# Optimization experiments

Hardware: AMD Instinct MI355X
Metric: run time of the kernel (lower is better)

Reference implementation:

```python
"""One inference step of a hybrid diffusion / flow-matching backbone (DEPTH = 4 interleaved layers).

Layer i uses token mixer (i mod 3): 0 = bidirectional S5 diagonal SSM (+GLU),
1 = chunked gMLP spatial gating, 2 = short gated convolution. Each mixer is followed
by a squared-ReLU MLP. Every sub-layer is pre-RMSNorm with adaLN shift/scale/gate from
SiLU(cond) through a per-layer linear map. Latent tokens are modulated by c (per request)
and context tokens by the learned c_ctx. Context tokens read only context tokens. Latent
S5 scans start from the final context scan state of the same direction. Conv and chunk-MLP
mixers treat context and latent as separate sequences.

Inputs:
  x_prompt      (BATCH, SEQ, D_MODEL)            context tokens of new requests (group i)
  x_sample      (DEC_BATCH, DEC_SEQ, D_MODEL)    noisy latent grid tokens (group ii)
  state_ssm_re  (DEC_BATCH, N_SSM_LAYERS, 2, SSM_GROUPS, SSM_STATE)  cached final context
  state_ssm_im  (same)                            S5 states (real / imag), dir 0 = fwd, 1 = bwd
  c             (DEC_BATCH, D_MODEL)             conditioning vectors of group (ii)
  c_ctx         (D_MODEL,)                       learned context modulation vector
  ... weights.
Outputs (tuple):
  y_prompt      (BATCH, SEQ, D_MODEL)
  y_sample      (DEC_BATCH, DEC_SEQ, D_MODEL)
  new_state_re  (BATCH, N_SSM_LAYERS, 2, SSM_GROUPS, SSM_STATE)
  new_state_im  (BATCH, N_SSM_LAYERS, 2, SSM_GROUPS, SSM_STATE)
"""
import math
import jax, jax.numpy as jnp
from jax import lax

D_MODEL = 1024
BATCH = 32
SEQ = 256
DEPTH = 4
DEC_BATCH = 4
DEC_SEQ = 1024

GRID_W = 64
N_MIXERS = 3
N_SSM_LAYERS = (DEPTH + 2) // 3
N_GMLP_LAYERS = (DEPTH + 1) // 3
N_CONV_LAYERS = DEPTH // 3

SSM_WIDTH = D_MODEL
SSM_GROUP = 16
SSM_GROUPS = SSM_WIDTH // SSM_GROUP
SSM_STATE = 64
N_DIR = 2
DT_MIN = 1e-3
DT_MAX = 1e-1

GMLP_WIDTH = 2 * D_MODEL
GMLP_CHUNK = 128
GMLP_GROUP_DIM = 128
GMLP_GROUPS = GMLP_WIDTH // GMLP_GROUP_DIM

CONV_WIDTH = 3
FFN_HIDDEN = 4 * D_MODEL
N_MOD = 6
EPS = 1e-6


def rms_norm(x, g):
    xf = x.astype(jnp.float32)
    y = xf * lax.rsqrt(jnp.mean(xf * xf, axis=-1, keepdims=True) + EPS)
    return (y * g.astype(jnp.float32)).astype(x.dtype)


def layer_norm_plain(x):
    xf = x.astype(jnp.float32)
    mu = jnp.mean(xf, axis=-1, keepdims=True)
    xc = xf - mu
    return (xc * lax.rsqrt(jnp.mean(xc * xc, axis=-1, keepdims=True) + EPS)).astype(x.dtype)


def adaln(cond, w, b):
    m = jax.nn.silu(cond) @ w + b
    return jnp.split(m[:, None, :], N_MOD, axis=-1)


def modulate(h, shift, scale):
    return h * (1.0 + scale) + shift


def grid_pos_embed(n_tokens):
    rows = n_tokens // GRID_W
    t = jnp.arange(rows * GRID_W)
    r = (t // GRID_W).astype(jnp.float32)
    col = (t % GRID_W).astype(jnp.float32)
    quarter = D_MODEL // 4
    freq = 1.0 / (10000.0 ** (jnp.arange(quarter, dtype=jnp.float32) / quarter))
    ar = r[:, None] * freq
    ac = col[:, None] * freq
    return jnp.concatenate([jnp.sin(ar), jnp.cos(ar), jnp.sin(ac), jnp.cos(ac)], axis=-1)


def cmul(ar, ai, br, bi):
    return ar * br - ai * bi, ar * bi + ai * br


def _scan_combine(e1, e2):
    a1r, a1i, b1r, b1i = e1
    a2r, a2i, b2r, b2i = e2
    ar, ai = cmul(a2r, a2i, a1r, a1i)
    br, bi = cmul(a2r, a2i, b1r, b1i)
    return ar, ai, br + b2r, bi + b2i


def zoh(lam_re, lam_im, log_dt, b_re, b_im):
    dt = jnp.exp(log_dt.astype(jnp.float32))[..., None]
    lr = lam_re.astype(jnp.float32)
    li = lam_im.astype(jnp.float32)
    mag = jnp.exp(lr * dt)
    ab_re = mag * jnp.cos(li * dt)
    ab_im = mag * jnp.sin(li * dt)
    den = lr * lr + li * li
    nr, ni = cmul(ab_re - 1.0, ab_im, lr, -li)
    f_re, f_im = nr / den, ni / den
    bb_re, bb_im = cmul(f_re[..., None], f_im[..., None], b_re.astype(jnp.float32), b_im.astype(jnp.float32))
    return ab_re, ab_im, bb_re, bb_im


def ssm_mixer(h, w_in, lam_re, lam_im, log_dt, b_re, b_im, c_re, c_im, d_skip, w_out, h0_re, h0_im):
    """Bidirectional S5 over positions. h (B,L,D). h0 (B,2,G,N) or None (zero start).
    Returns output (B,L,D) and per-direction state sequences (B,L,G,N) re/im."""
    bsz, length, _ = h.shape
    u = (h @ w_in).astype(jnp.float32)
    ug = u.reshape(bsz, length, SSM_GROUPS, SSM_GROUP)
    ab_re, ab_im, bb_re, bb_im = zoh(lam_re, lam_im, log_dt, b_re, b_im)
    bu_re = jnp.einsum('blgp,kgnp->kblgn', ug, bb_re)
    bu_im = jnp.einsum('blgp,kgnp->kblgn', ug, bb_im)
    y = d_skip.astype(jnp.float32) * u
    states = []
    for k, rev in ((0, False), (1, True)):
        a_re = jnp.broadcast_to(ab_re[k][None, None], bu_re[k].shape)
        a_im = jnp.broadcast_to(ab_im[k][None, None], bu_im[k].shape)
        acr, aci, sr, si = lax.associative_scan(_scan_combine, (a_re, a_im, bu_re[k], bu_im[k]), reverse=rev, axis=1)
        if h0_re is not None:
            pr, pim = cmul(acr, aci, h0_re[:, k][:, None].astype(jnp.float32), h0_im[:, k][:, None].astype(jnp.float32))
            sr, si = sr + pr, si + pim
        yk = (jnp.einsum('blgn,gpn->blgp', sr, c_re[k].astype(jnp.float32))
              - jnp.einsum('blgn,gpn->blgp', si, c_im[k].astype(jnp.float32)))
        y = y + yk.reshape(bsz, length, SSM_WIDTH)
        states.append((sr, si))
    z = jax.nn.gelu(y.astype(h.dtype))
    a, g = jnp.split(z @ w_out, 2, axis=-1)
    return a * jax.nn.sigmoid(g), states[0], states[1]


def gmlp_mixer(h, w_in, w_s, b_s, w_out):
    bsz, length, _ = h.shape
    z = jax.nn.gelu(h @ w_in)
    u, v = jnp.split(z, 2, axis=-1)
    v = layer_norm_plain(v)
    vc = v.reshape(bsz, length // GMLP_CHUNK, GMLP_CHUNK, GMLP_GROUPS, GMLP_GROUP_DIM)
    s = jnp.einsum('gpq,bcqgd->bcpgd', w_s, vc) + b_s.T[None, None, :, :, None]
    return (u * s.reshape(bsz, length, GMLP_WIDTH)) @ w_out


def conv_mixer(h, w_in, conv_w, w_out):
    gb, gc, xh = jnp.split(h @ w_in, 3, axis=-1)
    y = lax.conv_general_dilated(gc * xh, conv_w[:, None, :], window_strides=(1,),
                                 padding=((CONV_WIDTH // 2, CONV_WIDTH // 2),),
                                 dimension_numbers=('NWC', 'WIO', 'NWC'),
                                 feature_group_count=D_MODEL)
    return (gb * y) @ w_out


def sqrelu_ffn(h, w1, w2):
    return jnp.square(jax.nn.relu(h @ w1)) @ w2


def setup_inputs(seed: int = 0) -> dict:
    key = jax.random.key(seed)
    ks = jax.random.split(key, 32)
    f32 = jnp.float32

    def nrm(k, shape, scale):
        return jax.random.normal(k, shape, f32) * scale

    n_idx = jnp.arange(SSM_STATE, dtype=f32)
    ssm_shape = (N_SSM_LAYERS, N_DIR, SSM_GROUPS, SSM_STATE)
    return {
        "x_prompt": nrm(ks[0], (BATCH, SEQ, D_MODEL), 1.0),
        "x_sample": nrm(ks[1], (DEC_BATCH, DEC_SEQ, D_MODEL), 1.0),
        "state_ssm_re": nrm(ks[2], (DEC_BATCH, N_SSM_LAYERS, N_DIR, SSM_GROUPS, SSM_STATE), 0.05),
        "state_ssm_im": nrm(ks[3], (DEC_BATCH, N_SSM_LAYERS, N_DIR, SSM_GROUPS, SSM_STATE), 0.05),
        "c": nrm(ks[4], (DEC_BATCH, D_MODEL), 1.0),
        "c_ctx": nrm(ks[5], (D_MODEL,), 1.0),
        "w_mod": nrm(ks[6], (DEPTH, D_MODEL, N_MOD * D_MODEL), 0.5 * D_MODEL ** -0.5),
        "b_mod": nrm(ks[7], (DEPTH, N_MOD * D_MODEL), 0.01),
        "g_mix": 1.0 + nrm(ks[8], (DEPTH, D_MODEL), 0.02),
        "g_ffn": 1.0 + nrm(ks[9], (DEPTH, D_MODEL), 0.02),
        "ffn_w1": nrm(ks[10], (DEPTH, D_MODEL, FFN_HIDDEN), D_MODEL ** -0.5),
        "ffn_w2": nrm(ks[11], (DEPTH, FFN_HIDDEN, D_MODEL), FFN_HIDDEN ** -0.5),
        "ssm_w_in": nrm(ks[12], (N_SSM_LAYERS, D_MODEL, SSM_WIDTH), D_MODEL ** -0.5),
        "ssm_lam_re": -0.5 + nrm(ks[13], ssm_shape, 0.01),
        "ssm_lam_im": math.pi * n_idx + nrm(ks[14], ssm_shape, 0.01),
        "ssm_log_dt": jax.random.uniform(ks[15], (N_SSM_LAYERS, N_DIR, SSM_GROUPS), f32,
                                         minval=math.log(DT_MIN), maxval=math.log(DT_MAX)),
        "ssm_b_re": nrm(ks[16], ssm_shape + (SSM_GROUP,), (2.0 * SSM_GROUP) ** -0.5),
        "ssm_b_im": nrm(ks[17], ssm_shape + (SSM_GROUP,), (2.0 * SSM_GROUP) ** -0.5),
        "ssm_c_re": nrm(ks[18], (N_SSM_LAYERS, N_DIR, SSM_GROUPS, SSM_GROUP, SSM_STATE), (2.0 * SSM_STATE) ** -0.5),
        "ssm_c_im": nrm(ks[19], (N_SSM_LAYERS, N_DIR, SSM_GROUPS, SSM_GROUP, SSM_STATE), (2.0 * SSM_STATE) ** -0.5),
        "ssm_d": nrm(ks[20], (N_SSM_LAYERS, SSM_WIDTH), 1.0),
        "ssm_w_out": nrm(ks[21], (N_SSM_LAYERS, SSM_WIDTH, 2 * D_MODEL), SSM_WIDTH ** -0.5),
        "gmlp_w_in": nrm(ks[22], (N_GMLP_LAYERS, D_MODEL, 2 * GMLP_WIDTH), D_MODEL ** -0.5),
        "gmlp_w_s": nrm(ks[23], (N_GMLP_LAYERS, GMLP_GROUPS, GMLP_CHUNK, GMLP_CHUNK), GMLP_CHUNK ** -0.5),
        "gmlp_b_s": 1.0 + nrm(ks[24], (N_GMLP_LAYERS, GMLP_GROUPS, GMLP_CHUNK), 0.02),
        "gmlp_w_out": nrm(ks[25], (N_GMLP_LAYERS, GMLP_WIDTH, D_MODEL), GMLP_WIDTH ** -0.5),
        "conv_w_in": nrm(ks[26], (N_CONV_LAYERS, D_MODEL, 3 * D_MODEL), D_MODEL ** -0.5),
        "conv_w": nrm(ks[27], (N_CONV_LAYERS, CONV_WIDTH, D_MODEL), CONV_WIDTH ** -0.5),
        "conv_w_out": nrm(ks[28], (N_CONV_LAYERS, D_MODEL, D_MODEL), D_MODEL ** -0.5),
        "g_final": 1.0 + nrm(ks[29], (D_MODEL,), 0.02),
    }


def reference(x_prompt, x_sample, state_ssm_re, state_ssm_im, c, c_ctx, w_mod, b_mod, g_mix, g_ffn,
              ffn_w1, ffn_w2, ssm_w_in, ssm_lam_re, ssm_lam_im, ssm_log_dt, ssm_b_re, ssm_b_im,
              ssm_c_re, ssm_c_im, ssm_d, ssm_w_out, gmlp_w_in, gmlp_w_s, gmlp_b_s, gmlp_w_out,
              conv_w_in, conv_w, conv_w_out, g_final):
    xp = x_prompt
    n_lat = x_sample.shape[1]
    xs = x_sample + grid_pos_embed(n_lat).astype(x_sample.dtype)[None]
    cond_p = c_ctx[None, :]
    new_re, new_im = [], []
    for i in range(DEPTH):
        kind, j = i % N_MIXERS, i // N_MIXERS
        mp = adaln(cond_p, w_mod[i], b_mod[i])
        ms = adaln(c, w_mod[i], b_mod[i])
        hp = modulate(rms_norm(xp, g_mix[i]), mp[0], mp[1])
        hs = modulate(rms_norm(xs, g_mix[i]), ms[0], ms[1])
        if kind == 0:
            sp = (ssm_w_in[j], ssm_lam_re[j], ssm_lam_im[j], ssm_log_dt[j], ssm_b_re[j], ssm_b_im[j],
                  ssm_c_re[j], ssm_c_im[j], ssm_d[j], ssm_w_out[j])
            op, (fr, fi), (br, bi) = ssm_mixer(hp, *sp, None, None)
            os_, _, _ = ssm_mixer(hs, *sp, state_ssm_re[:, j], state_ssm_im[:, j])
            new_re.append(jnp.stack([fr[:, -1], br[:, 0]], axis=1))
            new_im.append(jnp.stack([fi[:, -1], bi[:, 0]], axis=1))
        elif kind == 1:
            op = gmlp_mixer(hp, gmlp_w_in[j], gmlp_w_s[j], gmlp_b_s[j], gmlp_w_out[j])
            os_ = gmlp_mixer(hs, gmlp_w_in[j], gmlp_w_s[j], gmlp_b_s[j], gmlp_w_out[j])
        else:
            op = conv_mixer(hp, conv_w_in[j], conv_w[j], conv_w_out[j])
            os_ = conv_mixer(hs, conv_w_in[j], conv_w[j], conv_w_out[j])
        xp = xp + mp[2] * op.astype(xp.dtype)
        xs = xs + ms[2] * os_.astype(xs.dtype)
        xp = xp + mp[5] * sqrelu_ffn(modulate(rms_norm(xp, g_ffn[i]), mp[3], mp[4]), ffn_w1[i], ffn_w2[i])
        xs = xs + ms[5] * sqrelu_ffn(modulate(rms_norm(xs, g_ffn[i]), ms[3], ms[4]), ffn_w1[i], ffn_w2[i])
    y_prompt = rms_norm(xp, g_final)
    y_sample = rms_norm(xs, g_final)
    return (y_prompt, y_sample, jnp.stack(new_re, axis=1), jnp.stack(new_im, axis=1))
```

## Files before the change

### kernel.hip

```cpp
#include <hip/hip_runtime.h>
#include <cstdio>
#include <cstdint>
#include <hip/hip_cooperative_groups.h>
namespace mk {
namespace cg = cooperative_groups;
#define LAS __attribute__((address_space(3)))
#define GAS __attribute__((address_space(1)))
typedef unsigned short bf16_t;
typedef short bf16x8 __attribute__((ext_vector_type(8)));
typedef short s16x4 __attribute__((ext_vector_type(4)));
typedef float f32x4 __attribute__((ext_vector_type(4)));
typedef float f32x2 __attribute__((ext_vector_type(2)));
typedef unsigned u32x4 __attribute__((ext_vector_type(4)));
typedef unsigned u32x2 __attribute__((ext_vector_type(2)));

constexpr int D = 1024, M = 12288, MP = 8192, FF = 4096, NCH = 768;
constexpr float EPS = 1e-6f;
constexpr int BM = 256, BK = 64, HALF = 128, HTB = HALF * BK * 2, STAGE_BYTES = 8 * HTB, NXCD = 8, WGM = 8;

typedef __bf16 bf16x2_t __attribute__((ext_vector_type(2)));
__device__ __forceinline__ unsigned cvt_pk_bf16(float lo, float hi) { const f32x2 v = {lo, hi}; const bf16x2_t b = __builtin_convertvector(v, bf16x2_t); return __builtin_bit_cast(unsigned, b); }
__device__ __forceinline__ unsigned f2bf(float f) { unsigned u = __builtin_bit_cast(unsigned, f); return (u + 0x7fffu + ((u >> 16) & 1u)) >> 16; }
__device__ __forceinline__ float bf_lo(unsigned w) { return __uint_as_float(w << 16); }
__device__ __forceinline__ float bf_hi(unsigned w) { return __uint_as_float(w & 0xffff0000u); }
__device__ __forceinline__ float rcp_f(float x) { return __builtin_amdgcn_rcpf(x); }
__device__ __forceinline__ float rsq_f(float x) { return __builtin_amdgcn_rsqf(x); }
__device__ __forceinline__ float gelu_tanh(float x) {
    const float t = x * x * (0.044715f * -2.0f * 0.7978845608028654f * 1.4426950408889634f) + (-2.0f * 0.7978845608028654f * 1.4426950408889634f);
    return x * rcp_f(1.0f + __builtin_amdgcn_exp2f(x * t));
}
__device__ __forceinline__ float sigmoid_f(float x) { return rcp_f(1.0f + __builtin_amdgcn_exp2f(x * -1.4426950408889634f)); }
__device__ __forceinline__ int lane_id() { return (int)__builtin_amdgcn_mbcnt_hi(~0u, __builtin_amdgcn_mbcnt_lo(~0u, 0u)); }
__device__ __forceinline__ int cond_of_pm(int pm) { return pm < 32 ? 0 : 1 + ((pm - 32) >> 2); }
__device__ __forceinline__ int cond_of_row(int row) { return row < MP ? 0 : 1 + ((row - MP) >> 10); }

__host__ __device__ __forceinline__ int lds_byte(int r, int c) { const int st = (r >> 4) * 2 + (c >> 5), rr = r & 15, cc = c & 31, ob = rr * 64 + cc * 2; return st * 1024 + (ob ^ (((ob >> 9) & 1) << 5)); }
__host__ __device__ __forceinline__ void stage_rc(int b, int& R, int& C) { const int st = b / 1024, sb = b % 1024, swz = sb ^ (((sb >> 9) & 1) << 5); R = (st >> 1) * 16 + swz / 64; C = (st & 1) * 32 + (swz % 64) / 2; }
__host__ __device__ __forceinline__ int perm32(int rho) { const int n = rho >> 4, i = rho & 15; return 8 * (i >> 2) + 4 * n + (i & 3); }

struct Unit { int pm, pn; };
struct Gemm { const GAS char* A; const GAS char* Bt; int K; int lda; int ldb; size_t kstepA, hstepA, tstepA; int mode; };
struct ARowMajor { static __device__ __forceinline__ unsigned voff(int R, int C, int lda) { return (unsigned)(R * lda + C) * 2u; } };
struct AGroupChunk { static __device__ __forceinline__ unsigned voff(int R, int C, int) { return (unsigned)((((C >> 4) * NCH + (R >> 4)) * 256) + (R & 15) * 16 + (C & 15)) * 2u; } };
__device__ inline Gemm gemm_rowmajor(const GAS void* A, int lda, const GAS void* Bt, int ldb, int K) {
    Gemm g; g.A = (const GAS char*)A; g.Bt = (const GAS char*)Bt; g.K = K; g.lda = lda; g.ldb = ldb; g.kstepA = BK * 2; g.hstepA = (size_t)HALF * lda * 2; g.tstepA = 2 * g.hstepA; g.mode = 0; return g; }
__device__ inline Gemm gemm_groupchunk(const GAS void* A, const GAS void* Bt, int ldb, int K) {
    Gemm g; g.A = (const GAS char*)A; g.Bt = (const GAS char*)Bt; g.K = K; g.lda = 0; g.ldb = ldb; g.kstepA = (size_t)4 * NCH * 256 * 2; g.hstepA = 8 * 256 * 2; g.tstepA = 16 * 256 * 2; g.mode = 0; return g; }

struct StaticOrder {
    int nM, nN, nwg, G, c;
    __host__ __device__ void init(int M_, int N_, int G_, int c_) { nM = M_ / BM; nN = N_ / BM; nwg = nM * nN; G = G_; c = c_; }
    __host__ __device__ bool next(int i, Unit& u) const {
        const long L = (long)i * G + c; if (L >= nwg) return false;
        int wgid = (int)L; { const int q = nwg / NXCD, r = nwg % NXCD, xcd = wgid % NXCD, off = wgid / NXCD; wgid = (xcd < r ? xcd * (q + 1) : r * (q + 1) + (xcd - r) * q) + off; }
        const int nig = WGM * nN, gid = wgid / nig, fm = gid * WGM, gsz = (nM - fm) < WGM ? (nM - fm) : WGM;
        u.pm = fm + ((wgid % nig) % gsz); u.pn = (wgid % nig) / gsz; return true;
    }
};
struct SsmOrder {
    int G, c;
    __host__ __device__ bool next(int i, Unit& u) const { const int L = i * G + c; if (L >= 192) return false; u.pm = L; u.pn = L / 3; return true; }
};

template <class Epi, class AL, class Sched>
__device__ __forceinline__ void gemm_phase(LAS unsigned char* lds, const Gemm g, const Sched& S, const Epi& E, int wave_) {
    int tid = wave_ * 64 + lane_id(); asm volatile("" : "+v"(tid));
    const int wid = __builtin_amdgcn_readfirstlane(tid >> 6), lane = tid & 63, wr = wid >> 2, wc = wid & 3, fr = lane & 15, fq = lane >> 4;
    const int K = g.K, nt = K / BK;
    unsigned voffA[2], voffB[2];
#pragma unroll
    for (int i = 0; i < 2; ++i) { int R, C; stage_rc(tid * 16 + i * 8192, R, C); const int Rb = Epi::PERM ? ((R & ~31) + perm32(R & 31)) : R;
        voffA[i] = AL::voff(R, C, g.lda); voffB[i] = (unsigned)(Rb * g.ldb + C) * 2u; }
    const size_t kstepA = g.kstepA, hstepA = g.hstepA, tstepA = g.tstepA;
    const size_t kstepB = (size_t)(BK * 2), hstepB = (size_t)HALF * g.ldb * 2, tstepB = 2 * hstepB;
    const unsigned ldsw = (unsigned)wid * 1024u;
    const int aoff = lds_byte(wr * 64 + fr, fq * 8), boff = lds_byte(wc * 32 + fr, fq * 8);
#define PG8_SA(b, h) (((b) * 2 + (h)) * HTB)
#define PG8_SB(b, h) ((4 + (b) * 2 + (h)) * HTB)
#define PG8_STAGE(bufoff, gbase, voff) do { _Pragma("unroll") for (int _i = 0; _i < 2; ++_i) \
        __builtin_amdgcn_global_load_lds((const GAS unsigned*)((const GAS char*)(gbase) + (voff)[_i]), (LAS unsigned*)(lds + (bufoff) + ldsw + _i * 8192), 16, 0, 0); } while (0)
#define PG8_LDA(dst, b, h) do { _Pragma("unroll") for (int m = 0; m < 4; ++m) _Pragma("unroll") for (int k = 0; k < 2; ++k) dst[m][k] = *(const LAS bf16x8*)(lds + PG8_SA(b, h) + aoff + m * 2048 + k * 1024); } while (0)
#define PG8_LDB(dst, b, h) do { _Pragma("unroll") for (int n = 0; n < 2; ++n) _Pragma("unroll") for (int k = 0; k < 2; ++k) dst[n][k] = *(const LAS bf16x8*)(lds + PG8_SB(b, h) + boff + n * 2048 + k * 1024); } while (0)
#define PG8_MMA(ai, bj, At, Bt) do { __builtin_amdgcn_s_setprio(1); _Pragma("unroll") for (int m = 0; m < 4; ++m) _Pragma("unroll") for (int n = 0; n < 2; ++n) _Pragma("unroll") for (int k = 0; k < 2; ++k) \
        acc[ai][bj][m][n] = __builtin_amdgcn_mfma_f32_16x16x32_bf16(Bt[n][k], At[m][k], acc[ai][bj][m][n], 0, 0, 0); __builtin_amdgcn_s_setprio(0); } while (0)
#define PG8_WAIT_V(n) asm volatile("s_waitcnt vmcnt(" #n ")" ::: "memory")
#define PG8_WAIT_L(n) asm volatile("s_waitcnt lgkmcnt(" #n ")" ::: "memory")
#define PG8_BAR __builtin_amdgcn_s_barrier()
#define PG8_SCHED __builtin_amdgcn_sched_barrier(0)
    Unit cur, nxt; int ui = 0;
    if (!S.next(0, cur)) return;
    f32x4 acc[2][2][4][2];
#pragma unroll
    for (int a = 0; a < 2; ++a)
#pragma unroll
        for (int b = 0; b < 2; ++b)
#pragma unroll
            for (int m = 0; m < 4; ++m)
#pragma unroll
                for (int n = 0; n < 2; ++n) acc[a][b][m][n] = (f32x4){0.f, 0.f, 0.f, 0.f};
    bf16x8 At[4][2], B0[2][2], B1[2][2];
    const GAS char* cA = g.A + (size_t)cur.pm * tstepA; const GAS char* cB = g.Bt + (size_t)cur.pn * tstepB;
    PG8_STAGE(PG8_SB(0, 0), cB, voffB); PG8_STAGE(PG8_SB(0, 1), cB + hstepB, voffB); PG8_STAGE(PG8_SA(0, 0), cA, voffA); PG8_STAGE(PG8_SA(0, 1), cA + hstepA, voffA);
    if (wr == 1) PG8_BAR;
    PG8_WAIT_V(2); PG8_BAR;
    PG8_STAGE(PG8_SB(1, 0), cB + kstepB, voffB); PG8_STAGE(PG8_SA(1, 0), cA + kstepA, voffA); PG8_STAGE(PG8_SB(1, 1), cB + hstepB + kstepB, voffB);
    PG8_WAIT_V(6); PG8_BAR;
    for (;;) {
        const bool has_next = S.next(ui + 1, nxt);
        const GAS char* nA = has_next ? g.A + (size_t)nxt.pm * tstepA : cA; const GAS char* nB = has_next ? g.Bt + (size_t)nxt.pn * tstepB : cB;
        for (int t = 0; t < nt; t += 2) {
            const bool last = (t == nt - 2);
            const GAS char* a1 = cA + (size_t)(t + 1) * kstepA;
            const GAS char* a2 = last ? nA : cA + (size_t)(t + 2) * kstepA; const GAS char* b2 = last ? nB : cB + (size_t)(t + 2) * kstepB;
            const GAS char* a3 = a2 + kstepA; const GAS char* b3 = b2 + kstepB;
            PG8_LDB(B0, 0, 0); PG8_LDB(B1, 0, 1); PG8_SCHED; PG8_LDA(At, 0, 0); PG8_STAGE(PG8_SA(1, 1), a1 + hstepA, voffA);
            PG8_WAIT_V(8); PG8_WAIT_L(0); PG8_BAR; PG8_MMA(0, 0, At, B0); PG8_MMA(0, 1, At, B1); PG8_BAR; PG8_SCHED;
            PG8_LDA(At, 0, 1); PG8_STAGE(PG8_SB(0, 0), b2, voffB); PG8_STAGE(PG8_SB(0, 1), b2 + hstepB, voffB); PG8_STAGE(PG8_SA(0, 0), a2, voffA);
            PG8_WAIT_V(8); PG8_WAIT_L(0); PG8_BAR; PG8_MMA(1, 0, At, B0); PG8_MMA(1, 1, At, B1); PG8_BAR; PG8_SCHED;
            PG8_LDB(B0, 1, 0); PG8_LDB(B1, 1, 1); PG8_SCHED; PG8_LDA(At, 1, 0); PG8_STAGE(PG8_SA(0, 1), a2 + hstepA, voffA);
            PG8_WAIT_V(8); PG8_WAIT_L(0); PG8_BAR; PG8_MMA(0, 0, At, B0); PG8_MMA(0, 1, At, B1); PG8_BAR; PG8_SCHED;
            PG8_LDA(At, 1, 1); PG8_STAGE(PG8_SB(1, 0), b3, voffB); PG8_STAGE(PG8_SB(1, 1), b3 + hstepB, voffB); PG8_STAGE(PG8_SA(1, 0), a3, voffA);
            PG8_WAIT_V(8); PG8_WAIT_L(0); PG8_BAR; PG8_MMA(1, 0, At, B0); PG8_MMA(1, 1, At, B1); PG8_BAR; PG8_SCHED;
        }
        if (wr == 0) PG8_BAR;
        int el_ = lane_id(); asm volatile("" : "+v"(el_));
        const int efr = el_ & 15, efq = el_ >> 4;
#ifdef MK_RANGE
        if constexpr (!Epi::AFTER_DRAIN) { if (g.mode != 1) E(acc, cur, ui, lds, wr, wc, efr, efq); else { asm volatile("" :: "v"(acc[0][0][0][0]), "v"(acc[1][1][3][1])); } }
#else
        if constexpr (!Epi::AFTER_DRAIN) E(acc, cur, ui, lds, wr, wc, efr, efq);
#endif
        if (!has_next) break;
#pragma unroll
        for (int a = 0; a < 2; ++a)
#pragma unroll
            for (int b = 0; b < 2; ++b)
#pragma unroll
                for (int m = 0; m < 4; ++m)
#pragma unroll
                    for (int n = 0; n < 2; ++n) acc[a][b][m][n] = (f32x4){0.f, 0.f, 0.f, 0.f};
        cur = nxt; cA = nA; cB = nB; ++ui;
        if (wr == 1) PG8_BAR;
    }
    PG8_WAIT_V(0);
    PG8_BAR;
    if constexpr (Epi::AFTER_DRAIN) E.fused(acc, cur, wr, wc, fr, fq, lds, tid);
#undef PG8_SA
#undef PG8_SB
#undef PG8_STAGE
#undef PG8_LDA
#undef PG8_LDB
#undef PG8_MMA
#undef PG8_WAIT_V
#undef PG8_WAIT_L
#undef PG8_BAR
#undef PG8_SCHED
}

typedef const f32x4 (&AccRef)[2][2][4][2];

constexpr int PTR_OFF = STAGE_BYTES + 256 + 10240;
__device__ __forceinline__ unsigned long long ldsptr(const LAS unsigned char* lds, int k) { const unsigned long long v = ((const LAS unsigned long long*)(lds + PTR_OFF))[k];
    return ((unsigned long long)(unsigned)__builtin_amdgcn_readfirstlane((int)(unsigned)(v >> 32)) << 32) | (unsigned)__builtin_amdgcn_readfirstlane((int)(unsigned)v); }
__device__ __forceinline__ const GAS float* inp(const LAS unsigned char* lds, int k) { return (const GAS float*)ldsptr(lds, k); }
constexpr int TAB_OFF = STAGE_BYTES + 256, T_RS = TAB_OFF, T_SW = T_RS + 3072, T_GATE = T_SW + 3072, T_GSN = T_GATE + 2048;
template <class Sched> __device__ __forceinline__ void fill_tables_in(LAS unsigned char* lds, const Sched& S, const GAS float* rowss, const GAS float* sw, int swld, int tid) {
    LAS float* trs = (LAS float*)(lds + T_RS); LAS float* tsw = (LAS float*)(lds + T_SW);
#pragma unroll 1
    for (int i = 0; i < 3; ++i) { Unit u; if (!S.next(i, u)) break;
        if (tid < 256) { const GAS f32x4* p = (const GAS f32x4*)(rowss + (size_t)(u.pm * BM + tid) * 32);
            const f32x4 a = ((p[0] + p[1]) + (p[2] + p[3])) + ((p[4] + p[5]) + (p[6] + p[7]));
            trs[i * 256 + tid] = rsq_f(((a[0] + a[1]) + (a[2] + a[3])) * (1.0f / D) + EPS); }
        else tsw[i * 256 + tid - 256] = sw[(unsigned)(cond_of_pm(u.pm) * swld + u.pn * BM + tid - 256)];
    }
    __syncthreads();
}
template <int NCOL, class Sched> __device__ __forceinline__ void fill_tables_res(LAS unsigned char* lds, const Sched& S, const GAS float* gate, const GAS float* gsn, int tid) {
    LAS float* tg = (LAS float*)(lds + T_GATE); LAS float* tn = (LAS float*)(lds + T_GSN);
#pragma unroll 1
    for (int i = 0; i < 2; ++i) { Unit u; if (!S.next(i, u)) break; const int ci = cond_of_pm(u.pm);
        if (tid < NCOL) tg[i * 256 + tid] = gate[(unsigned)(ci * 6144 + u.pn * NCOL + tid)];
        else if (tid >= 256 && tid < 256 + NCOL) tn[i * 256 + tid - 256] = gsn ? gsn[(unsigned)(ci * 1024 + u.pn * NCOL + tid - 256)] : 0.f;
    }
    __syncthreads();
}
__device__ __forceinline__ void load_rstd(const LAS unsigned char* lds, int ui, int wr, int fr, float (&rs)[2][4]) {
    const LAS float* trs = (const LAS float*)(lds + T_RS) + ui * 256 + wr * 64 + fr;
#pragma unroll
    for (int ai = 0; ai < 2; ++ai)
#pragma unroll
        for (int m = 0; m < 4; ++m) rs[ai][m] = trs[ai * HALF + m * 16];
}

template <int ACT, int LDC> struct EpiIn {
    static constexpr bool PERM = true, AFTER_DRAIN = false;
    GAS bf16_t* O; GAS float* vstat;
    __device__ __forceinline__ void operator()(AccRef acc, const Unit& u, int ui, const LAS unsigned char* lds, int wr, int wc, int fr, int fq) const {
        const int row0 = u.pm * BM + wr * 64 + fr, col0 = u.pn * BM + wc * 32 + 8 * fq;
        float rs[2][4]; load_rstd(lds, ui, wr, fr, rs);
        const LAS float* swp = (const LAS float*)(lds + T_SW) + ui * 256 + wc * 32 + 8 * fq;
        const bool stats = ACT == 2 && u.pn >= 8;
#pragma unroll
        for (int bj = 0; bj < 2; ++bj) {
            const f32x4 b0 = *(const LAS f32x4*)(swp + bj * HALF), b1 = *(const LAS f32x4*)(swp + bj * HALF + 4);
#pragma unroll
            for (int ai = 0; ai < 2; ++ai)
#pragma unroll
                for (int m = 0; m < 4; ++m) {
                    const unsigned r = (unsigned)(row0 + ai * HALF + m * 16);
                    f32x4 v0 = acc[ai][bj][m][0] * rs[ai][m] + b0, v1 = acc[ai][bj][m][1] * rs[ai][m] + b1;
                    if (ACT == 1) {
#pragma unroll
                        for (int j = 0; j < 4; ++j) { const float a = fmaxf(v0[j], 0.f), b = fmaxf(v1[j], 0.f); v0[j] = a * a; v1[j] = b * b; } }
                    if (ACT == 2) {
#pragma unroll
                        for (int j = 0; j < 4; ++j) { v0[j] = gelu_tanh(v0[j]); v1[j] = gelu_tanh(v1[j]); } }
                    u32x4 w; w.x = cvt_pk_bf16(v0[0], v0[1]); w.y = cvt_pk_bf16(v0[2], v0[3]); w.z = cvt_pk_bf16(v1[0], v1[1]); w.w = cvt_pk_bf16(v1[2], v1[3]);
                    *(GAS u32x4*)(O + (r * (unsigned)LDC + (unsigned)(col0 + bj * HALF))) = w;
                    if (ACT == 2) { if (stats) {
                        float a = (v0[0] + v0[1]) + (v0[2] + v0[3]) + (v1[0] + v1[1]) + (v1[2] + v1[3]);
                        float b = (v0[0] * v0[0] + v0[1] * v0[1]) + (v0[2] * v0[2] + v0[3] * v0[3]) + (v1[0] * v1[0] + v1[1] * v1[1]) + (v1[2] * v1[2] + v1[3] * v1[3]);
                        a += __shfl_xor(a, 16); a += __shfl_xor(a, 32); b += __shfl_xor(b, 16); b += __shfl_xor(b, 32);
                        if (fq == 0) *(GAS f32x2*)(vstat + (r * 64u + (unsigned)(((u.pn - 8) * 2 + bj) * 4 + wc)) * 2u) = (f32x2){a, b}; } }
                }
        }
    }
};
struct EpiU {
    static constexpr bool PERM = true, AFTER_DRAIN = false;
    GAS bf16_t* UgS;
    __device__ __forceinline__ void operator()(AccRef acc, const Unit& u, int ui, const LAS unsigned char* lds, int wr, int wc, int fr, int fq) const {
        const int col0 = u.pn * BM + wc * 32 + 8 * fq;
        float rs[2][4]; load_rstd(lds, ui, wr, fr, rs);
        const LAS float* swp = (const LAS float*)(lds + T_SW) + ui * 256 + wc * 32 + 8 * fq;
#pragma unroll
        for (int bj = 0; bj < 2; ++bj) {
            const f32x4 b0 = *(const LAS f32x4*)(swp + bj * HALF), b1 = *(const LAS f32x4*)(swp + bj * HALF + 4);
            const int g = (col0 + bj * HALF) >> 4, p0 = (col0 & 15);
#pragma unroll
            for (int ai = 0; ai < 2; ++ai)
#pragma unroll
                for (int m = 0; m < 4; ++m) {
                    const f32x4 v0 = acc[ai][bj][m][0] * rs[ai][m] + b0, v1 = acc[ai][bj][m][1] * rs[ai][m] + b1;
                    u32x4 w; w.x = cvt_pk_bf16(v0[0], v0[1]); w.y = cvt_pk_bf16(v0[2], v0[3]); w.z = cvt_pk_bf16(v1[0], v1[1]); w.w = cvt_pk_bf16(v1[2], v1[3]);
                    const int chunk = u.pm * 16 + ai * 8 + wr * 4 + m;
                    *(GAS u32x4*)(UgS + ((unsigned)(g * NCH + chunk) * 512u + (unsigned)(fr * 16 + p0))) = w;
                }
        }
    }
};
struct EpiScan {
    static constexpr bool PERM = true, AFTER_DRAIN = true;
    GAS bf16_t* UgS; const GAS float* lamT; const GAS float* h0_re; const GAS float* h0_im; GAS float* new_re; GAS float* new_im; int j;
    static __device__ __forceinline__ int lidx(int row, int col) { return row * 128 + ((((col >> 2) ^ row) & 31) << 2) + (col & 3); }
    __device__ __forceinline__ void fused(AccRef acc, const Unit& u, int wr, int wc, int fr, int fq, LAS unsigned char* lds, int tid) const {
        LAS float* T = (LAS float*)lds;
        const int g = u.pn, mt = u.pm - 3 * g, n = tid & 63, slot = __builtin_amdgcn_readfirstlane(tid >> 6);
        const int len = mt < 2 ? 16 : 64, nsq = mt < 2 ? 2 : (slot < 4 ? 1 : 0), sl0 = mt < 2 ? slot * 2 : slot;
#pragma unroll 1
        for (int k = 0; k < 2; ++k) {
#pragma unroll
            for (int ai = 0; ai < 2; ++ai)
#pragma unroll
                for (int m = 0; m < 4; ++m) { const int row = ai * HALF + wr * 64 + m * 16 + fr;
#pragma unroll
                    for (int nn = 0; nn < 2; ++nn) { const int col = wc * 32 + 8 * fq + 4 * nn; *(LAS f32x4*)(T + lidx(row, col)) = k == 0 ? acc[ai][0][m][nn] : acc[ai][1][m][nn]; } }
            __syncthreads();
            const float lr = lamT[(((unsigned)j * 64 + g) * 2 + k) * 128 + 2 * n], li = lamT[(((unsigned)j * 64 + g) * 2 + k) * 128 + 2 * n + 1];
            for (int q = 0; q < nsq; ++q) {
                const int sl = sl0 + q, r0 = sl * len;
                float sr = 0.f, si = 0.f;
                if (mt == 2) { const unsigned o = ((((unsigned)sl * 2 + j) * 2 + k) * 64 + g) * 64 + n; sr = h0_re[o]; si = h0_im[o]; }
                GAS bf16_t* so = UgS + ((size_t)g * NCH + mt * 256) * 512 + 256 + k * 128 + n;
                for (int i = 0; i < len; ++i) {
                    const int row = k == 0 ? r0 + i : r0 + len - 1 - i;
                    so[(unsigned)row * 512u] = (bf16_t)f2bf(sr); so[(unsigned)row * 512u + 64u] = (bf16_t)f2bf(si);
                    const float ar = T[lidx(row, n)], ai2 = T[lidx(row, 64 + n)];
                    const float nr = lr * sr - li * si + ar, ni = lr * si + li * sr + ai2; sr = nr; si = ni;
                }
                if (mt < 2) { const unsigned o = ((((unsigned)(mt * 16 + sl) * 2 + j) * 2 + k) * 64 + g) * 64 + n; new_re[o] = sr; new_im[o] = si; }
            }
            __syncthreads();
        }
    }
};
struct EpiY {
    static constexpr bool PERM = true, AFTER_DRAIN = false;
    GAS bf16_t* Zg;
    __device__ __forceinline__ void operator()(AccRef acc, const Unit& u, int ui, const LAS unsigned char* lds, int wr, int wc, int fr, int fq) const {
        const int row0 = u.pm * BM + wr * 64 + fr, col0 = wc * 32 + 8 * fq;
#pragma unroll
        for (int ai = 0; ai < 2; ++ai)
#pragma unroll
            for (int m = 0; m < 4; ++m) { GAS bf16_t* rp = Zg + (size_t)(row0 + ai * HALF + m * 16) * 256 + col0;
#pragma unroll
                for (int bj = 0; bj < 2; ++bj) { const f32x4 v0 = acc[ai][bj][m][0], v1 = acc[ai][bj][m][1];
                    u32x4 w; w.x = cvt_pk_bf16(gelu_tanh(v0[0]), gelu_tanh(v0[1])); w.y = cvt_pk_bf16(gelu_tanh(v0[2]), gelu_tanh(v0[3]));
                    w.z = cvt_pk_bf16(gelu_tanh(v1[0]), gelu_tanh(v1[1])); w.w = cvt_pk_bf16(gelu_tanh(v1[2]), gelu_tanh(v1[3]));
                    *(GAS u32x4*)(rp + bj * HALF) = w; } }
    }
};
template <bool GATED> struct EpiRes {
    static constexpr bool PERM = true, AFTER_DRAIN = false;
    GAS float* X; GAS bf16_t* XN; GAS float* rowss_next; bool has_next;
    __device__ __forceinline__ void operator()(AccRef acc, const Unit& u, int ui, const LAS unsigned char* lds, int wr, int wc, int fr, int fq) const {
        constexpr int NB = GATED ? 1 : 2, NBATCH = 2 * NB;
        const int row0 = u.pm * BM + wr * 64 + fr, col0 = u.pn * (GATED ? HALF : BM) + wc * 32 + 8 * fq;
        const LAS float* tg = (const LAS float*)(lds + T_GATE) + ui * 256 + wc * 32 + 8 * fq; const LAS float* tn = (const LAS float*)(lds + T_GSN) + ui * 256 + wc * 32 + 8 * fq;
        f32x4 x0_[2][2], x1_[2][2], x2_[2][2];
#define RES_LOAD(dst, b_) do { const int bj_ = (b_) / 4, ai_ = ((b_) / 2) % 2, mh_ = (b_) % 2; _Pragma("unroll") for (int mm = 0; mm < 2; ++mm) { \
            const GAS float* xp = X + ((unsigned)(row0 + ai_ * HALF + (mh_ * 2 + mm) * 16) * (unsigned)D + (unsigned)(col0 + bj_ * HALF)); dst[mm][0] = *(const GAS f32x4*)xp; dst[mm][1] = *(const GAS f32x4*)(xp + 4); } } while (0)
#define RES_PROC(src, b_) do { const int bj = (b_) / 4, ai = ((b_) / 2) % 2, mh = (b_) % 2; \
            const f32x4 g0 = *(const LAS f32x4*)(tg + bj * HALF), g1 = *(const LAS f32x4*)(tg + bj * HALF + 4), n0 = *(const LAS f32x4*)(tn + bj * HALF), n1 = *(const LAS f32x4*)(tn + bj * HALF + 4); \
            _Pragma("unroll") for (int mm = 0; mm < 2; ++mm) { const int m = mh * 2 + mm; \
                const unsigned r = (unsigned)(row0 + ai * HALF + m * 16), off = r * (unsigned)D + (unsigned)(col0 + bj * HALF); \
                f32x4 v0 = acc[ai][bj][m][0], v1 = acc[ai][bj][m][1]; \
                if (GATED) { const f32x4 q0 = acc[ai][1][m][0], q1 = acc[ai][1][m][1]; \
                    _Pragma("unroll") for (int j = 0; j < 4; ++j) { v0[j] *= sigmoid_f(q0[j]); v1[j] *= sigmoid_f(q1[j]); } } \
                const f32x4 x0 = src[mm][0] + g0 * v0, x1 = src[mm][1] + g1 * v1; \
                *(GAS f32x4*)(X + off) = x0; *(GAS f32x4*)(X + off + 4) = x1; \
                if (has_next) { \
                    float a = (x0[0] * x0[0] + x0[1] * x0[1]) + (x0[2] * x0[2] + x0[3] * x0[3]) + (x1[0] * x1[0] + x1[1] * x1[1]) + (x1[2] * x1[2] + x1[3] * x1[3]); \
                    const f32x4 y0 = x0 * n0, y1 = x1 * n1; \
                    u32x4 w; w.x = cvt_pk_bf16(y0[0], y0[1]); w.y = cvt_pk_bf16(y0[2], y0[3]); w.z = cvt_pk_bf16(y1[0], y1[1]); w.w = cvt_pk_bf16(y1[2], y1[3]); \
                    *(GAS u32x4*)(XN + off) = w; \
                    a += __shfl_xor(a, 16); a += __shfl_xor(a, 32); \
                    if (fq == 0) rowss_next[r * 32u + (unsigned)(GATED ? u.pn * 4 + wc : (u.pn * 2 + bj) * 4 + wc)] = a; } } } while (0)
        constexpr int NBT = 4 * NB;
        RES_LOAD(x0_, 0); RES_LOAD(x1_, 1); RES_LOAD(x2_, 2);
        RES_PROC(x0_, 0); RES_LOAD(x0_, 3);
        RES_PROC(x1_, 1); if (NBT > 4) RES_LOAD(x1_, 4);
        RES_PROC(x2_, 2); if (NBT > 4) RES_LOAD(x2_, 5);
        RES_PROC(x0_, 3);
        if (NBT > 4) { RES_LOAD(x0_, 6); RES_PROC(x1_, 4); RES_LOAD(x1_, 7); RES_PROC(x2_, 5); RES_PROC(x0_, 6); RES_PROC(x1_, 7); }
#undef RES_LOAD
#undef RES_PROC
    }
};

#define XB_TMO      128
#define XB_XCNT(j)  (256  + 64 * (j))
#define XB_XSUB(j)  (1280 + 64 * (j))
#define XB_XGEN(j)  (2304 + 64 * (j))
#define XB_TOP      3328
#define XB_TOPGEN   3392
#define XCD_BAR_WORDS 3456
#define XB_SPIN_CAP (1u << 18)
__device__ __forceinline__ unsigned xb_ld(GAS unsigned* p)              { return __hip_atomic_load(p, __ATOMIC_RELAXED, __HIP_MEMORY_SCOPE_AGENT); }
__device__ __forceinline__ unsigned xb_add(GAS unsigned* p, unsigned v) { return __hip_atomic_fetch_add(p, v, __ATOMIC_RELAXED, __HIP_MEMORY_SCOPE_AGENT); }
__device__ __forceinline__ unsigned xb_xcc_id() { return (unsigned)__builtin_amdgcn_s_getreg((3 << 11) | 20) & 0xFu; }
#define XB_SPIN(cond, bar) do { unsigned _sp = 0; while (cond) { __builtin_amdgcn_s_sleep(1); \
    if ((++_sp & 255u) == 0u) { if (xb_ld(&(bar)[XB_TMO])) break; if (_sp > XB_SPIN_CAP) { (void)xb_add(&(bar)[XB_TMO], 1u); break; } } } } while (0)
struct XcdBarrier { GAS unsigned* bar; unsigned x; volatile LAS unsigned* st; };
__device__ __forceinline__ XcdBarrier xcd_barrier_post(GAS unsigned* bar, volatile LAS unsigned* st) {
    XcdBarrier b; b.bar = bar; b.x = xb_xcc_id(); b.st = st;
    if (threadIdx.x == 0) (void)xb_add(&bar[XB_XCNT(b.x)], 1u);
    return b;
}
__device__ __forceinline__ void xcd_barrier_complete(GAS unsigned* bar, unsigned x, unsigned& nloc, unsigned& nx) {
    const unsigned G = gridDim.x * gridDim.y * gridDim.z;
    unsigned sum, cnt, mine, sp = 0u;
    for (;;) {
        sum = 0u; cnt = 0u;
#pragma unroll 1
        for (unsigned j = 0; j < 16; ++j) { const unsigned c = xb_ld(&bar[XB_XCNT(j)]); sum += c; cnt += (c > 0u) ? 1u : 0u; }
        mine = xb_ld(&bar[XB_XCNT(x)]);
        if (sum == G) break;
        __builtin_amdgcn_s_sleep(1);
        if ((++sp & 255u) == 0u) { if (xb_ld(&bar[XB_TMO])) break; if (sp > XB_SPIN_CAP) { (void)xb_add(&bar[XB_TMO], 1u); break; } }
    }
    nloc = mine > 0u ? mine : 1u; nx = cnt > 0u ? cnt : 1u;
}
__device__ __forceinline__ void xcd_barrier(const XcdBarrier& b, bool leader) {
    asm volatile("s_waitcnt vmcnt(0)" ::: "memory");
    __syncthreads();
    if (leader) {
        GAS unsigned* bar = b.bar; unsigned bx_ = b.x;
        asm volatile("" : "+s"(bar), "+s"(bx_));
        __builtin_amdgcn_s_waitcnt(0);
        unsigned nloc = b.st[0], nx = b.st[1];
        if (nloc == 0u) { xcd_barrier_complete(bar, bx_, nloc, nx); b.st[0] = nloc; b.st[1] = nx; }
        const unsigned old = xb_add(&bar[XB_XSUB(bx_)], 1u);
        const unsigned gen = old / nloc;
        if (old + 1u == (gen + 1u) * nloc) {
            __builtin_amdgcn_fence(__ATOMIC_RELEASE, "agent");
            asm volatile("s_waitcnt vmcnt(0)" ::: "memory");
            const unsigned og = xb_add(&bar[XB_TOP], 1u);
            const unsigned tg = og / nx;
            if (og + 1u == (tg + 1u) * nx) xb_add(&bar[XB_TOPGEN], 1u);
            else XB_SPIN(xb_ld(&bar[XB_TOPGEN]) == tg, bar);
            __builtin_amdgcn_fence(__ATOMIC_ACQUIRE, "agent");
            xb_add(&bar[XB_XGEN(bx_)], 1u);
            asm volatile("s_waitcnt vmcnt(0)" ::: "memory");
        } else {
            XB_SPIN(xb_ld(&bar[XB_XGEN(bx_)]) == gen, bar);
            __builtin_amdgcn_fence(__ATOMIC_ACQUIRE, "agent");
            asm volatile("s_waitcnt vmcnt(0)" ::: "memory");
        }
    }
    __syncthreads();
}

constexpr size_t MiB = 1u << 20;
constexpr size_t WS_CTL = 0, CTL_BYTES = 2 * MiB;
constexpr int CW_BAR = 4096;
constexpr size_t WS_TAB = 2 * MiB;
constexpr size_t TAB_GSA = WS_TAB, TAB_GSB = TAB_GSA + 4 * 5 * 1024 * 4, TAB_SWA = TAB_GSB + 4 * 5 * 1024 * 4, TAB_SWB = TAB_SWA + 4 * 5 * 4096 * 4, TAB_LAMT = TAB_SWB + 4 * 5 * 4096 * 4;
static_assert(TAB_LAMT + 2 * 64 * 2 * 64 * 2 * 4 <= 4 * MiB, "tables");
constexpr size_t WS_W1 = 4 * MiB, WS_W2 = 36 * MiB, WS_SWIN = 68 * MiB, WS_SWOUT = 72 * MiB, WS_GWIN = 80 * MiB, WS_GWOUT = 88 * MiB, WS_GWS = 92 * MiB,
                 WS_CWIN = 93 * MiB, WS_CWOUT = 99 * MiB, WS_BTY = 101 * MiB, WS_BTS = 133 * MiB;
constexpr size_t WS_XN = 149 * MiB;
constexpr size_t WS_R = 173 * MiB;
constexpr size_t WS_R2 = 269 * MiB;
constexpr size_t WS_ROWSS = 317 * MiB;
constexpr size_t WS_VSTAT = 329 * MiB;
constexpr size_t WS_MODS = 335 * MiB;
constexpr size_t WS_END = 336 * MiB;

constexpr int LDS_BYTES = 147456;
constexpr int MISC_OFF = STAGE_BYTES;

struct Args { const float* in[30]; float* out; unsigned char* ws; int ph_lo, ph_hi; int mode, pad; };

__device__ __forceinline__ unsigned pk2(float lo, float hi) { return f2bf(lo) | (f2bf(hi) << 16); }
__device__ __forceinline__ float wave_sum(float v) {
#pragma unroll
    for (int o = 1; o < 64; o <<= 1) v += __shfl_xor(v, o);
    return v;
}
template <int MAP> __device__ __forceinline__ int rowmap(int n) {
    if (MAP == 1) { const int half = n >> 10, c = n & 1023; return (c >> 7) * 256 + half * 128 + (c & 127); }
    return n;
}
template <int MAP> __device__ __forceinline__ void transpose_item(const GAS float* W, int K, int N, GAS bf16_t* WT, LAS float* scr, int item, int lane) {
    const int nblk = N / 32, kb = item / nblk, nb = item % nblk, k0 = 64 * kb, n0 = 32 * nb;
    float wv[32];
#pragma unroll
    for (int i = 0; i < 32; ++i) wv[i] = W[(size_t)(k0 + 2 * i + (lane >> 5)) * N + n0 + (lane & 31)];
#pragma unroll
    for (int i = 0; i < 32; ++i) scr[(2 * i + (lane >> 5)) * 33 + (lane & 31)] = wv[i];
    asm volatile("s_waitcnt lgkmcnt(0)" ::: "memory");
    const int c = lane & 7;
#pragma unroll
    for (int j = 0; j < 4; ++j) { const int n = (lane >> 3) + 8 * j; const LAS float* s = scr + (8 * c) * 33 + n;
        u32x4 o; o.x = pk2(s[0 * 33], s[1 * 33]); o.y = pk2(s[2 * 33], s[3 * 33]); o.z = pk2(s[4 * 33], s[5 * 33]); o.w = pk2(s[6 * 33], s[7 * 33]);
        *(GAS u32x4*)(WT + (size_t)rowmap<MAP>(n0 + n) * K + k0 + 8 * c) = o; }
    asm volatile("s_waitcnt lgkmcnt(0)" ::: "memory");
}

__device__ __forceinline__ void ssm_build(const Args& a, int j, int g, LAS unsigned char* lds, GAS unsigned char* ws, int tid) {
    LAS float* PR = (LAS float*)lds;
    LAS float* PI = PR + 2 * 17 * 64;
    LAS float* BR = PI + 2 * 17 * 64;
    LAS float* BI = BR + 2 * 64 * 16;
    LAS float* CR = BI + 2 * 64 * 16;
    LAS float* CI = CR + 2 * 16 * 64;
    LAS float* WR = CI + 2 * 16 * 64;
    LAS float* WI = WR + 2 * 64 * 16;
    LAS float* KT = WI + 2 * 64 * 16;
    const GAS float* lam_re = inp(lds, 13); const GAS float* lam_im = inp(lds, 14); const GAS float* log_dt = inp(lds, 15);
    const GAS float* b_re = inp(lds, 16); const GAS float* b_im = inp(lds, 17); const GAS float* c_re = inp(lds, 18); const GAS float* c_im = inp(lds, 19); const GAS float* dsk = inp(lds, 20);
    __syncthreads();
    if (tid < 128) {
        const int k = tid >> 6, n = tid & 63, pidx = (j * 2 + k) * 64 + g;
        const float dt = expf(log_dt[pidx]);
        const float lr = lam_re[pidx * 64 + n], li = lam_im[pidx * 64 + n];
        for (int e = 0; e <= 16; ++e) { const float mag = expf((float)e * lr * dt); float sn, cs; sincosf((float)e * (li * dt), &sn, &cs); PR[(k * 17 + e) * 64 + n] = mag * cs; PI[(k * 17 + e) * 64 + n] = mag * sn; }
        const float mag = expf(lr * dt); const float abr = mag * cosf(li * dt), abi = mag * sinf(li * dt);
        const float den = lr * lr + li * li;
        const float nr = (abr - 1.0f) * lr + abi * li, ni = -(abr - 1.0f) * li + abi * lr;
        const float fr = nr / den, fi = ni / den;
        for (int p = 0; p < 16; ++p) { const float br = b_re[((size_t)pidx * 64 + n) * 16 + p], bi = b_im[((size_t)pidx * 64 + n) * 16 + p];
            BR[(k * 64 + n) * 16 + p] = fr * br - fi * bi; BI[(k * 64 + n) * 16 + p] = fr * bi + fi * br; }
        GAS float* lamT = (GAS float*)(ws + TAB_LAMT) + (((size_t)j * 64 + g) * 2 + k) * 128;
        lamT[2 * n] = PR[(k * 17 + 16) * 64 + n]; lamT[2 * n + 1] = PI[(k * 17 + 16) * 64 + n];
    }
    for (int i = tid; i < 2048; i += 512) { const int k = i >> 10, r = i & 1023; const size_t o = ((size_t)(j * 2 + k) * 64 + g) * 1024 + r; CR[i] = c_re[o]; CI[i] = c_im[o]; }
    __syncthreads();
    {
        const int k = tid >> 8, po = (tid >> 4) & 15, pi = tid & 15;
        for (int e = 0; e < 16; ++e) {
            for (int i = tid; i < 2048; i += 512) { const int kk = i >> 10, n = (i >> 4) & 63; const float pr = PR[(kk * 17 + e) * 64 + n], pim = PI[(kk * 17 + e) * 64 + n];
                WR[i] = pr * BR[i] - pim * BI[i]; WI[i] = pr * BI[i] + pim * BR[i]; }
            __syncthreads();
            float s = 0.f;
#pragma unroll 8
            for (int n = 0; n < 64; ++n) s += CR[(k * 16 + po) * 64 + n] * WR[(k * 64 + n) * 16 + pi] - CI[(k * 16 + po) * 64 + n] * WI[(k * 64 + n) * 16 + pi];
            KT[((k * 16 + e) * 16 + po) * 16 + pi] = s;
            __syncthreads();
        }
    }
    GAS bf16_t* BtY = (GAS bf16_t*)(ws + WS_BTY) + ((size_t)j * 64 + g) * 256 * 512;
    GAS bf16_t* BtS = (GAS bf16_t*)(ws + WS_BTS) + ((size_t)j * 64 + g) * 256 * 256;
    for (int pc = tid; pc < 256 * 32; pc += 512) {
        const int row = pc >> 5, kc = (pc & 31) * 8, t = row >> 4, po = row & 15, s = kc >> 4, pi0 = kc & 15;
        float v[8];
#pragma unroll
        for (int q = 0; q < 8; ++q) { const int pi = pi0 + q; float x = 0.f;
            if (s <= t) x += KT[((0 * 16 + (t - s)) * 16 + po) * 16 + pi];
            if (s >= t) x += KT[((1 * 16 + (s - t)) * 16 + po) * 16 + pi];
            if (s == t && pi == po) x += dsk[j * 1024 + g * 16 + po];
            v[q] = x; }
        u32x4 o; o.x = pk2(v[0], v[1]); o.y = pk2(v[2], v[3]); o.z = pk2(v[4], v[5]); o.w = pk2(v[6], v[7]);
        *(GAS u32x4*)(BtY + (size_t)row * 512 + kc) = o;
    }
    for (int pc = tid; pc < 256 * 32; pc += 512) {
        const int row = pc >> 5, kc = (pc & 31) * 8, t = row >> 4, po = row & 15, k = kc >> 7, ri = (kc >> 6) & 1, n0 = kc & 63;
        const int e = k == 0 ? t + 1 : 16 - t;
        float v[8];
#pragma unroll
        for (int q = 0; q < 8; ++q) { const int n = n0 + q; const float cr = CR[(k * 16 + po) * 64 + n], cim = CI[(k * 16 + po) * 64 + n], pr = PR[(k * 17 + e) * 64 + n], pim = PI[(k * 17 + e) * 64 + n];
            v[q] = ri == 0 ? (cr * pr - cim * pim) : -(cr * pim + cim * pr); }
        u32x4 o; o.x = pk2(v[0], v[1]); o.y = pk2(v[2], v[3]); o.z = pk2(v[4], v[5]); o.w = pk2(v[6], v[7]);
        *(GAS u32x4*)(BtY + (size_t)row * 512 + 256 + kc) = o;
    }
    for (int pc = tid; pc < 256 * 32; pc += 512) {
        const int row = pc >> 5, kc = (pc & 31) * 8, k = row >> 7, ri = (row >> 6) & 1, n = row & 63, s = kc >> 4, pi0 = kc & 15;
        const int e = k == 0 ? 15 - s : s;
        const float pr = PR[(k * 17 + e) * 64 + n], pim = PI[(k * 17 + e) * 64 + n];
        float v[8];
#pragma unroll
        for (int q = 0; q < 8; ++q) { const float br = BR[(k * 64 + n) * 16 + pi0 + q], bi = BI[(k * 64 + n) * 16 + pi0 + q]; v[q] = ri == 0 ? (pr * br - pim * bi) : (pr * bi + pim * br); }
        u32x4 o; o.x = pk2(v[0], v[1]); o.y = pk2(v[2], v[3]); o.z = pk2(v[4], v[5]); o.w = pk2(v[6], v[7]);
        *(GAS u32x4*)(BtS + (size_t)row * 256 + kc) = o;
    }
    __syncthreads();
}

__device__ __forceinline__ void mods_task(const Args& a, GAS float* mods, LAS unsigned char* lds, int task, int tid) {
    const int cg = task % 48, l = task / 48, wave = tid >> 6, lane = tid & 63, half = lane >> 5, c4 = lane & 31;
    const GAS float* c = inp(lds, 4); const GAS float* c_ctx = inp(lds, 5); const GAS float* w_mod = inp(lds, 6); const GAS float* b_mod = inp(lds, 7);
    LAS float* sil = (LAS float*)lds;
    LAS float* red = sil + 5 * 1024;
    __syncthreads();
    for (int i = tid; i < 5 * 1024; i += 512) { const int ci = i >> 10, k = i & 1023; const float v = ci == 0 ? c_ctx[k] : c[(ci - 1) * 1024 + k]; sil[i] = v / (1.0f + expf(-v)); }
    __syncthreads();
    const GAS float* w = w_mod + ((size_t)l * 1024 + wave * 128 + half) * 6144 + cg * 128 + c4 * 4;
    f32x4 acc[5];
#pragma unroll
    for (int ci = 0; ci < 5; ++ci) acc[ci] = (f32x4){0.f, 0.f, 0.f, 0.f};
#pragma unroll 1
    for (int b = 0; b < 2; ++b) {
        f32x4 wv[32];
#pragma unroll
        for (int i = 0; i < 32; ++i) wv[i] = *(const GAS f32x4*)(w + (size_t)(b * 64 + 2 * i) * 6144);
#pragma unroll
        for (int i = 0; i < 32; ++i) { const int k = wave * 128 + b * 64 + 2 * i + half;
#pragma unroll
            for (int ci = 0; ci < 5; ++ci) acc[ci] += wv[i] * sil[ci * 1024 + k]; }
    }
#pragma unroll
    for (int ci = 0; ci < 5; ++ci) {
#pragma unroll
        for (int q = 0; q < 4; ++q) acc[ci][q] += __shfl_xor(acc[ci][q], 32);
        if (half == 0) *(LAS f32x4*)(red + (wave * 5 + ci) * 128 + c4 * 4) = acc[ci]; }
    __syncthreads();
    for (int i = tid; i < 5 * 128; i += 512) { const int ci = i >> 7, cc = i & 127; float t = 0.f;
#pragma unroll
        for (int wv2 = 0; wv2 < 8; ++wv2) t += red[(wv2 * 5 + ci) * 128 + cc];
        mods[((size_t)l * 5 + ci) * 6144 + cg * 128 + cc] = t + b_mod[l * 6144 + cg * 128 + cc]; }
}

__device__ __forceinline__ void xinit_row(const LAS unsigned char* lds, GAS float* X, int row, int lane) {
    GAS f32x4* o = (GAS f32x4*)(X + (size_t)row * D) + lane;
    if (row < MP) { const GAS f32x4* s = (const GAS f32x4*)(inp(lds, 0) + (size_t)row * D) + lane;
#pragma unroll
        for (int q = 0; q < 4; ++q) o[64 * q] = s[64 * q];
        return; }
    const GAS f32x4* s = (const GAS f32x4*)(inp(lds, 1) + (size_t)(row - MP) * D) + lane;
    const int t = (row - MP) & 1023; const float rr = (float)(t >> 6), cc = (float)(t & 63);
    float freq[4];
#pragma unroll
    for (int e = 0; e < 4; ++e) freq[e] = expf(-(float)(4 * lane + e) * (9.210340371976184f / 256.0f));
    f32x4 v[4];
#pragma unroll
    for (int q = 0; q < 4; ++q) v[q] = s[64 * q];
#pragma unroll
    for (int e = 0; e < 4; ++e) { float sr, cr, sc, cc2; sincosf(rr * freq[e], &sr, &cr); sincosf(cc * freq[e], &sc, &cc2); v[0][e] += sr; v[1][e] += cr; v[2][e] += sc; v[3][e] += cc2; }
#pragma unroll
    for (int q = 0; q < 4; ++q) o[64 * q] = v[q];
}


__device__ __forceinline__ void sw_job(const GAS float* mods, int l, int sidx, const GAS bf16_t* WT, int N, GAS float* dst, int dld, int wv, int nw, int lane) {
    float sh[5][16];
#pragma unroll
    for (int ci = 0; ci < 5; ++ci) { const GAS float* sp = mods + ((size_t)l * 5 + ci) * 6144 + sidx * 1024 + lane * 16;
#pragma unroll
        for (int q = 0; q < 4; ++q) { const f32x4 v = *(const GAS f32x4*)(sp + 4 * q); sh[ci][4 * q] = v[0]; sh[ci][4 * q + 1] = v[1]; sh[ci][4 * q + 2] = v[2]; sh[ci][4 * q + 3] = v[3]; } }
    for (int r = wv * 8; r < N; r += nw * 8) {
        u32x4 w0[8], w1[8];
#pragma unroll
        for (int nn = 0; nn < 8; ++nn) { w0[nn] = *(const GAS u32x4*)(WT + (size_t)(r + nn) * D + lane * 16); w1[nn] = *(const GAS u32x4*)(WT + (size_t)(r + nn) * D + lane * 16 + 8); }
#pragma unroll
        for (int nn = 0; nn < 8; ++nn) {
            const float wf[16] = {bf_lo(w0[nn].x), bf_hi(w0[nn].x), bf_lo(w0[nn].y), bf_hi(w0[nn].y), bf_lo(w0[nn].z), bf_hi(w0[nn].z), bf_lo(w0[nn].w), bf_hi(w0[nn].w),
                                  bf_lo(w1[nn].x), bf_hi(w1[nn].x), bf_lo(w1[nn].y), bf_hi(w1[nn].y), bf_lo(w1[nn].z), bf_hi(w1[nn].z), bf_lo(w1[nn].w), bf_hi(w1[nn].w)};
#pragma unroll
            for (int ci = 0; ci < 5; ++ci) { float t = 0.f;
#pragma unroll
                for (int q = 0; q < 16; ++q) t += wf[q] * sh[ci][q];
                t = wave_sum(t);
                if (lane == 0) dst[ci * dld + r + nn] = t; }
        }
    }
}
__device__ __forceinline__ void sw_mix_job(GAS unsigned char* ws, const GAS float* mods, int l, int wv, int nw, int lane) {
    GAS float* swA = (GAS float*)(ws + TAB_SWA);
    if (l == 0) sw_job(mods, 0, 0, (const GAS bf16_t*)(ws + WS_SWIN), 1024, swA, 1024, wv, nw, lane);
    else if (l == 1) sw_job(mods, 1, 0, (const GAS bf16_t*)(ws + WS_GWIN), 4096, swA + 1 * 5 * 4096, 4096, wv, nw, lane);
    else if (l == 2) sw_job(mods, 2, 0, (const GAS bf16_t*)(ws + WS_CWIN), 3072, swA + 2 * 5 * 4096, 3072, wv, nw, lane);
    else sw_job(mods, 3, 0, (const GAS bf16_t*)(ws + WS_SWIN) + (size_t)D * D, 1024, swA + 3 * 5 * 4096, 1024, wv, nw, lane);
}
__device__ __forceinline__ void sw_ffn_job(GAS unsigned char* ws, const GAS float* mods, int l, int wv, int nw, int lane) {
    sw_job(mods, l, 3, (const GAS bf16_t*)(ws + WS_W1) + (size_t)l * D * FF, 4096, (GAS float*)(ws + TAB_SWB) + l * 5 * 4096, 4096, wv, nw, lane);
}

constexpr int NPH = 28;
#ifdef MK_RANGE
#define GMODE(g) g.mode = args.mode
#else
#define GMODE(g)
#endif
#ifndef MK_ALLCG
#define MK_ALLCG 0
#endif
__global__ void __launch_bounds__(512, 2) fwd(Args args) {
    extern __shared__ __attribute__((aligned(16))) unsigned char lds_raw[];
    LAS unsigned char* lds_k = (LAS unsigned char*)lds_raw;
    volatile LAS unsigned* MISC = (volatile LAS unsigned*)(lds_k + MISC_OFF);
    const int tid = threadIdx.x, lane = tid & 63, wave = __builtin_amdgcn_readfirstlane(tid >> 6);
    const int G = gridDim.x, bx = blockIdx.x;
    GAS unsigned* ctl = (GAS unsigned*)((GAS unsigned char*)args.ws + WS_CTL);
    for (int u = tid; u < 64; u += 512) MISC[u] = 0u;
    if (tid == 0) { LAS unsigned long long* pt = (LAS unsigned long long*)(lds_k + PTR_OFF);
#pragma unroll
        for (int k = 0; k < 30; ++k) pt[k] = (unsigned long long)args.in[k];
        pt[30] = (unsigned long long)args.out; pt[31] = (unsigned long long)args.ws; }
    __syncthreads();
    (void)xcd_barrier_post(ctl + CW_BAR, MISC + 8);
#ifdef MK_RANGE
    const int lo = args.ph_lo, hi = args.ph_hi;
#else
    constexpr int lo = 0, hi = 23;
#endif
    int ph = 0;
#define IN_PH (lo <= ph && ph < hi)
#define SEAM() do { if (IN_PH && ph + 1 < hi) { if (ph == 0 || MK_ALLCG) cg::this_grid().sync(); else { LAS unsigned char* lds_s_ = lds_k; asm volatile("" : "+s"(lds_s_)); XcdBarrier b_; b_.bar = (GAS unsigned*)((GAS unsigned char*)ldsptr(lds_s_, 31) + WS_CTL) + CW_BAR; b_.x = xb_xcc_id(); b_.st = (volatile LAS unsigned*)(lds_s_ + MISC_OFF) + 8; xcd_barrier(b_, wave == 0 && lane_id() == 0); } } ++ph; } while (0)

#define PH_PTRS() LAS unsigned char* lds = lds_k; asm volatile("" : "+s"(lds)); GAS unsigned char* ws = (GAS unsigned char*)ldsptr(lds, 31); asm volatile("" : "+s"(ws)); \
    int tid_o_ = wave * 64 + lane_id(); asm volatile("" : "+v"(tid_o_)); const int tid = tid_o_, lane = tid_o_ & 63; (void)tid; (void)lane; \
    const int vcu = (G % 8 == 0) ? (bx % 8) * (G / 8) + bx / 8 : bx, gw = vcu * 8 + wave, NGW = G * 8; (void)vcu; (void)gw; (void)NGW; \
    GAS float* X = (GAS float*)ldsptr(lds, 30); GAS bf16_t* XN = (GAS bf16_t*)(ws + WS_XN); GAS float* mods = (GAS float*)(ws + WS_MODS); \
    GAS float* gsA = (GAS float*)(ws + TAB_GSA); GAS float* gsB = (GAS float*)(ws + TAB_GSB); GAS float* swA = (GAS float*)(ws + TAB_SWA); GAS float* swB = (GAS float*)(ws + TAB_SWB); \
    GAS float* rowss = (GAS float*)(ws + WS_ROWSS); GAS float* vstat = (GAS float*)(ws + WS_VSTAT); \
    GAS bf16_t* Hb = (GAS bf16_t*)(ws + WS_R); GAS bf16_t* UgS = (GAS bf16_t*)(ws + WS_R); GAS float* Sloc = (GAS float*)(ws + WS_R + 48 * MiB); GAS bf16_t* Zg = (GAS bf16_t*)(ws + WS_R + 48 * MiB); GAS bf16_t* A2 = (GAS bf16_t*)(ws + WS_R2); \
    (void)X; (void)XN; (void)mods; (void)gsA; (void)gsB; (void)swA; (void)swB; (void)rowss; (void)vstat; (void)Hb; (void)UgS; (void)Sloc; (void)Zg; (void)A2;
#define PH_LAYER() const GAS float* rs_mix = rowss + (size_t)(2 * layer) * M * 32; GAS float* rs_ffn = rowss + (size_t)(2 * layer + 1) * M * 32; GAS float* rs_next = rowss + (size_t)((2 * layer + 2) & 7) * M * 32; \
    const GAS float* modl = mods + (size_t)layer * 5 * 6144; (void)rs_mix; (void)rs_ffn; (void)rs_next; (void)modl;

    if (IN_PH) { PH_PTRS();
        const bool ssm_blk = bx < 128 && G == 256;
        if (G == 256) { if (bx < 128) ssm_build(args, bx >> 6, bx & 63, lds, ws, tid); else for (int t = bx - 128; t < 192; t += 128) mods_task(args, mods, lds, t, tid); }
        else { for (int t = bx; t < 128; t += G) ssm_build(args, t >> 6, t & 63, lds, ws, tid); for (int t = bx; t < 192; t += G) mods_task(args, mods, lds, t, tid); }
        __syncthreads();
        LAS float* scr = (LAS float*)(lds + wave * 16384);
        constexpr int I_W1 = 2048, I_W2 = 2048, I_SI = 512, I_SO = 1024, I_GI = 2048, I_GO = 1024, I_CI = 1536, I_CO = 512;
        constexpr int NT = 4 * I_W1 + 4 * I_W2 + 2 * I_SI + 2 * I_SO + I_GI + I_GO + I_CI + I_CO;
        const int nvw = G == 256 ? 3072 : NGW;
        const int vid0 = G == 256 ? (ssm_blk ? bx * 8 + wave : 1024 + ((bx - 128) * 8 + wave) * 2) : bx * 8 + wave;
        for (int rep = 0; rep < ((G == 256 && !ssm_blk) ? 2 : 1); ++rep)
        for (int it = vid0 + rep; it < NT; it += nvw) {
            int r = it;
            if (r < 4 * I_W1) { const int l = r / I_W1; transpose_item<0>(inp(lds, 10) + (size_t)l * D * FF, D, FF, (GAS bf16_t*)(ws + WS_W1) + (size_t)l * D * FF, scr, r % I_W1, lane); continue; } r -= 4 * I_W1;
            if (r < 4 * I_W2) { const int l = r / I_W2; transpose_item<0>(inp(lds, 11) + (size_t)l * D * FF, FF, D, (GAS bf16_t*)(ws + WS_W2) + (size_t)l * D * FF, scr, r % I_W2, lane); continue; } r -= 4 * I_W2;
            if (r < 2 * I_SI) { const int l = r / I_SI; transpose_item<0>(inp(lds, 12) + (size_t)l * D * D, D, D, (GAS bf16_t*)(ws + WS_SWIN) + (size_t)l * D * D, scr, r % I_SI, lane); continue; } r -= 2 * I_SI;
            if (r < 2 * I_SO) { const int l = r / I_SO; transpose_item<1>(inp(lds, 21) + (size_t)l * D * 2048, D, 2048, (GAS bf16_t*)(ws + WS_SWOUT) + (size_t)l * D * 2048, scr, r % I_SO, lane); continue; } r -= 2 * I_SO;
            if (r < I_GI) { transpose_item<0>(inp(lds, 22), D, 4096, (GAS bf16_t*)(ws + WS_GWIN), scr, r, lane); continue; } r -= I_GI;
            if (r < I_GO) { transpose_item<0>(inp(lds, 25), 2048, D, (GAS bf16_t*)(ws + WS_GWOUT), scr, r, lane); continue; } r -= I_GO;
            if (r < I_CI) { transpose_item<0>(inp(lds, 26), D, 3072, (GAS bf16_t*)(ws + WS_CWIN), scr, r, lane); continue; } r -= I_CI;
            transpose_item<0>(inp(lds, 28), D, D, (GAS bf16_t*)(ws + WS_CWOUT), scr, r, lane);
        }
        {
            const GAS float* s = inp(lds, 23); GAS bf16_t* d = (GAS bf16_t*)(ws + WS_GWS);
            for (int i = (gw * 64 + lane) * 8; i < 16 * 128 * 128; i += NGW * 64 * 8) { const f32x4 a0 = *(const GAS f32x4*)(s + i), a1 = *(const GAS f32x4*)(s + i + 4);
                u32x4 o; o.x = pk2(a0[0], a0[1]); o.y = pk2(a0[2], a0[3]); o.z = pk2(a1[0], a1[1]); o.w = pk2(a1[2], a1[3]); *(GAS u32x4*)(d + i) = o; }
        }
        for (int row = gw; row < M; row += NGW) xinit_row(lds, X, row, lane);
    }
    SEAM();
    if (IN_PH) { PH_PTRS();
        for (int i = gw * 64 + lane; i < 4 * 5 * 1024; i += NGW * 64) { const int l = i / 5120, ci = (i / 1024) % 5, c = i & 1023;
            const GAS float* md = mods + ((size_t)l * 5 + ci) * 6144;
            gsA[i] = inp(lds, 8)[l * 1024 + c] * (1.0f + md[1024 + c]); gsB[i] = inp(lds, 9)[l * 1024 + c] * (1.0f + md[4 * 1024 + c]); }
        sw_mix_job(ws, mods, 0, gw, NGW, lane);
        for (int row = gw; row < M; row += 3 * NGW) {
            const GAS float* gm = inp(lds, 8);
            f32x4 v[3][4];
#pragma unroll
            for (int rr = 0; rr < 3; ++rr)
#pragma unroll
                for (int q = 0; q < 4; ++q) v[rr][q] = ((const GAS f32x4*)(X + (size_t)(row + rr * NGW) * D) + lane)[64 * q];
#pragma unroll
            for (int rr = 0; rr < 3; ++rr) {
                const int r = row + rr * NGW, ci = cond_of_row(r); const GAS float* md = mods + ((size_t)0 * 5 + ci) * 6144;
                float t = 0.f;
#pragma unroll
                for (int q = 0; q < 4; ++q) t += (v[rr][q][0] * v[rr][q][0] + v[rr][q][1] * v[rr][q][1]) + (v[rr][q][2] * v[rr][q][2] + v[rr][q][3] * v[rr][q][3]);
                t = wave_sum(t);
                if (lane < 32) rowss[(size_t)r * 32 + lane] = lane == 0 ? t : 0.f;
                GAS u32x2* o = (GAS u32x2*)(XN + (size_t)r * D) + lane;
#pragma unroll
                for (int q = 0; q < 4; ++q) { const int c = 256 * q + 4 * lane; const f32x4 gg = *(const GAS f32x4*)(gm + c), sc = *(const GAS f32x4*)(md + 1024 + c);
                    const f32x4 y = v[rr][q] * gg * (sc + 1.0f); u32x2 w; w.x = cvt_pk_bf16(y[0], y[1]); w.y = cvt_pk_bf16(y[2], y[3]); o[64 * q] = w; }
            }
        }
    }
    SEAM();
#pragma unroll 1
    for (int layer = 0; layer < 4; ++layer) {
        const int kind = layer % 3, j = layer / 3;
        if (kind == 0) {
            if (IN_PH) { PH_PTRS(); PH_LAYER(); Gemm g = gemm_rowmajor(XN, D, (const GAS bf16_t*)(ws + WS_SWIN) + (size_t)j * D * D, D, D); GMODE(g); StaticOrder S; S.init(M, D, G, bx);
                fill_tables_in(lds, S, rs_mix, swA + layer * 5 * 4096, 1024, tid); EpiU E{UgS}; gemm_phase<EpiU, ARowMajor, StaticOrder>(lds, g, S, E, wave);
                if (layer == 0 && bx >= 192) sw_ffn_job(ws, mods, 0, (bx - 192) * 8 + wave, (G - 192) * 8, lane); }
            SEAM();
            if (IN_PH) { PH_PTRS(); PH_LAYER(); SsmOrder S{G, bx};
                { Gemm g = gemm_rowmajor(UgS, 512, (const GAS bf16_t*)(ws + WS_BTS) + (size_t)j * 64 * 256 * 256, 256, 256); GMODE(g);
                  EpiScan E{UgS, (const GAS float*)(ws + TAB_LAMT), inp(lds, 2), inp(lds, 3), (GAS float*)ldsptr(lds, 30) + (size_t)M * D, (GAS float*)ldsptr(lds, 30) + (size_t)M * D + 32 * 2 * 2 * 64 * 64, j};
                  gemm_phase<EpiScan, ARowMajor, SsmOrder>(lds, g, S, E, wave); }
                asm volatile("s_waitcnt vmcnt(0)" ::: "memory"); __syncthreads(); __builtin_amdgcn_fence(__ATOMIC_ACQUIRE, "agent"); asm volatile("s_waitcnt vmcnt(0)" ::: "memory"); __syncthreads();
                { Gemm g = gemm_rowmajor(UgS, 512, (const GAS bf16_t*)(ws + WS_BTY) + (size_t)j * 64 * 256 * 512, 512, 512); GMODE(g);
                  EpiY E{Zg}; gemm_phase<EpiY, ARowMajor, SsmOrder>(lds, g, S, E, wave); } }
            SEAM();
            if (IN_PH) { PH_PTRS(); PH_LAYER(); Gemm g = gemm_groupchunk(Zg, (const GAS bf16_t*)(ws + WS_SWOUT) + (size_t)j * D * 2048, D, D); GMODE(g); StaticOrder S; S.init(M, 2048, G, bx);
                fill_tables_res<128>(lds, S, modl + 2 * 1024, gsB + layer * 5 * 1024, tid); EpiRes<true> E{X, XN, rs_ffn, true}; gemm_phase<EpiRes<true>, AGroupChunk, StaticOrder>(lds, g, S, E, wave); }
            SEAM();
        } else if (kind == 1) {
            if (IN_PH) { PH_PTRS(); PH_LAYER(); Gemm g = gemm_rowmajor(XN, D, (const GAS bf16_t*)(ws + WS_GWIN), D, D); GMODE(g); StaticOrder S; S.init(M, 4096, G, bx);
                fill_tables_in(lds, S, rs_mix, swA + layer * 5 * 4096, 4096, tid); EpiIn<2, 4096> E{Hb, vstat}; gemm_phase<EpiIn<2, 4096>, ARowMajor, StaticOrder>(lds, g, S, E, wave); }
            SEAM();
            if (IN_PH) { PH_PTRS(); PH_LAYER();
                const GAS bf16_t* Wsb = (const GAS bf16_t*)(ws + WS_GWS); const GAS float* b_s = inp(lds, 24);
                constexpr int VST = 288;
                for (int unit = vcu; unit < 96 * 16; unit += G) {
                    const int c = unit >> 4, g = unit & 15, row0 = c * 128;
                    __syncthreads();
                    LAS f32x2* mr = (LAS f32x2*)(lds + 128 * VST);
                    if (tid < 128) { const GAS f32x4* p = (const GAS f32x4*)(vstat + (size_t)(row0 + tid) * 128); float s1 = 0.f, s2 = 0.f;
#pragma unroll
                        for (int q = 0; q < 32; ++q) { const f32x4 v = p[q]; s1 += v[0] + v[2]; s2 += v[1] + v[3]; }
                        const float mu = s1 * (1.0f / 2048.0f), var = s2 * (1.0f / 2048.0f) - mu * mu; mr[tid] = (f32x2){mu, rsq_f(fmaxf(var, 0.f) + EPS)}; }
                    __syncthreads();
#pragma unroll
                    for (int i = 0; i < 4; ++i) { const int pc = tid + 512 * i, q = pc >> 4, d8 = pc & 15;
                        const u32x4 w = *(const GAS u32x4*)(Hb + (size_t)(row0 + q) * 4096 + 2048 + g * 128 + d8 * 8);
                        const f32x2 st = mr[q]; const float mu = st[0], rstd = st[1];
                        u32x4 o; o.x = cvt_pk_bf16((bf_lo(w.x) - mu) * rstd, (bf_hi(w.x) - mu) * rstd); o.y = cvt_pk_bf16((bf_lo(w.y) - mu) * rstd, (bf_hi(w.y) - mu) * rstd);
                        o.z = cvt_pk_bf16((bf_lo(w.z) - mu) * rstd, (bf_hi(w.z) - mu) * rstd); o.w = cvt_pk_bf16((bf_lo(w.w) - mu) * rstd, (bf_hi(w.w) - mu) * rstd);
                        *(LAS u32x4*)(lds + q * VST + d8 * 16) = o; }
                    __syncthreads();
                    f32x4 acc[8];
#pragma unroll
                    for (int nt = 0; nt < 8; ++nt) acc[nt] = (f32x4){0.f, 0.f, 0.f, 0.f};
                    const int fr = lane & 15, fq = lane >> 4;
#pragma unroll
                    for (int kk = 0; kk < 4; ++kk) {
                        const bf16x8 wf = *(const GAS bf16x8*)(Wsb + ((size_t)g * 128 + wave * 16 + fr) * 128 + kk * 32 + fq * 8);
#pragma unroll
                        for (int nt = 0; nt < 8; ++nt) {
                            const LAS unsigned char* p0 = lds + (kk * 32 + fq * 8 + (fr >> 2)) * VST + (nt * 16 + 4 * (fr & 3)) * 2;
                            const s16x4 lo4 = __builtin_bit_cast(s16x4, __builtin_amdgcn_ds_read_tr16_b64_v4i16((LAS s16x4*)p0));
                            const s16x4 hi4 = __builtin_bit_cast(s16x4, __builtin_amdgcn_ds_read_tr16_b64_v4i16((LAS s16x4*)(p0 + 4 * VST)));
                            const bf16x8 vf = {lo4[0], lo4[1], lo4[2], lo4[3], hi4[0], hi4[1], hi4[2], hi4[3]};
                            acc[nt] = __builtin_amdgcn_mfma_f32_16x16x32_bf16(vf, wf, acc[nt], 0, 0, 0);
                        }
                    }
                    const int p = wave * 16 + fr, row = row0 + p; const float bs = b_s[g * 128 + p];
#pragma unroll
                    for (int nt = 0; nt < 8; ++nt) { const int ch = g * 128 + nt * 16 + 4 * fq;
                        const u32x2 uu = *(const GAS u32x2*)(Hb + (size_t)row * 4096 + ch);
                        u32x2 o; o.x = cvt_pk_bf16(bf_lo(uu.x) * (acc[nt][0] + bs), bf_hi(uu.x) * (acc[nt][1] + bs)); o.y = cvt_pk_bf16(bf_lo(uu.y) * (acc[nt][2] + bs), bf_hi(uu.y) * (acc[nt][3] + bs));
                        *(GAS u32x2*)(A2 + (size_t)row * 2048 + ch) = o; }
                }
                __syncthreads();
            }
            SEAM();
            if (IN_PH) { PH_PTRS(); PH_LAYER(); Gemm g = gemm_rowmajor(A2, 2048, (const GAS bf16_t*)(ws + WS_GWOUT), 2048, 2048); GMODE(g); StaticOrder S; S.init(M, D, G, bx);
                fill_tables_res<256>(lds, S, modl + 2 * 1024, gsB + layer * 5 * 1024, tid); EpiRes<false> E{X, XN, rs_ffn, true}; gemm_phase<EpiRes<false>, ARowMajor, StaticOrder>(lds, g, S, E, wave); }
            SEAM();
        } else {
            if (IN_PH) { PH_PTRS(); PH_LAYER(); Gemm g = gemm_rowmajor(XN, D, (const GAS bf16_t*)(ws + WS_CWIN), D, D); GMODE(g); StaticOrder S; S.init(M, 3072, G, bx);
                fill_tables_in(lds, S, rs_mix, swA + layer * 5 * 4096, 3072, tid); EpiIn<0, 3072> E{Hb, nullptr}; gemm_phase<EpiIn<0, 3072>, ARowMajor, StaticOrder>(lds, g, S, E, wave); }
            SEAM();
            if (IN_PH) { PH_PTRS(); PH_LAYER();
                const GAS float* cw = inp(lds, 27);
                for (int it = gw * 64 + lane; it < M * 128; it += NGW * 64) {
                    const int row = it >> 7, c8 = (it & 127) * 8;
                    const int L = row < MP ? 256 : 1024, t = row < MP ? (row & 255) : ((row - MP) & 1023);
                    const GAS bf16_t* pr = Hb + (size_t)row * 3072 + c8;
                    float y[8];
#pragma unroll
                    for (int q = 0; q < 8; ++q) y[q] = 0.f;
#pragma unroll
                    for (int w = 0; w < 3; ++w) { const int tt = t + w - 1; if (tt < 0 || tt >= L) continue;
                        const u32x4 gc = *(const GAS u32x4*)(pr + (ptrdiff_t)(w - 1) * 3072 + 1024), xh = *(const GAS u32x4*)(pr + (ptrdiff_t)(w - 1) * 3072 + 2048);
                        const f32x4 k0 = *(const GAS f32x4*)(cw + w * 1024 + c8), k1 = *(const GAS f32x4*)(cw + w * 1024 + c8 + 4);
                        y[0] += k0[0] * bf_lo(gc.x) * bf_lo(xh.x); y[1] += k0[1] * bf_hi(gc.x) * bf_hi(xh.x); y[2] += k0[2] * bf_lo(gc.y) * bf_lo(xh.y); y[3] += k0[3] * bf_hi(gc.y) * bf_hi(xh.y);
                        y[4] += k1[0] * bf_lo(gc.z) * bf_lo(xh.z); y[5] += k1[1] * bf_hi(gc.z) * bf_hi(xh.z); y[6] += k1[2] * bf_lo(gc.w) * bf_lo(xh.w); y[7] += k1[3] * bf_hi(gc.w) * bf_hi(xh.w); }
                    const u32x4 gb = *(const GAS u32x4*)pr;
                    u32x4 o; o.x = cvt_pk_bf16(bf_lo(gb.x) * y[0], bf_hi(gb.x) * y[1]); o.y = cvt_pk_bf16(bf_lo(gb.y) * y[2], bf_hi(gb.y) * y[3]);
                    o.z = cvt_pk_bf16(bf_lo(gb.z) * y[4], bf_hi(gb.z) * y[5]); o.w = cvt_pk_bf16(bf_lo(gb.w) * y[6], bf_hi(gb.w) * y[7]);
                    *(GAS u32x4*)(A2 + (size_t)row * D + c8) = o;
                }
            }
            SEAM();
            if (IN_PH) { PH_PTRS(); PH_LAYER(); Gemm g = gemm_rowmajor(A2, D, (const GAS bf16_t*)(ws + WS_CWOUT), D, D); GMODE(g); StaticOrder S; S.init(M, D, G, bx);
                fill_tables_res<256>(lds, S, modl + 2 * 1024, gsB + layer * 5 * 1024, tid); EpiRes<false> E{X, XN, rs_ffn, true}; gemm_phase<EpiRes<false>, ARowMajor, StaticOrder>(lds, g, S, E, wave); }
            SEAM();
        }
        if (IN_PH) { PH_PTRS(); PH_LAYER(); Gemm g = gemm_rowmajor(XN, D, (const GAS bf16_t*)(ws + WS_W1) + (size_t)layer * D * FF, D, D); GMODE(g); StaticOrder S; S.init(M, FF, G, bx);
            fill_tables_in(lds, S, rs_ffn, swB + layer * 5 * 4096, 4096, tid); EpiIn<1, 4096> E{Hb, nullptr}; gemm_phase<EpiIn<1, 4096>, ARowMajor, StaticOrder>(lds, g, S, E, wave); }
        SEAM();
        if (IN_PH) { PH_PTRS(); PH_LAYER(); Gemm g = gemm_rowmajor(Hb, FF, (const GAS bf16_t*)(ws + WS_W2) + (size_t)layer * D * FF, FF, FF); GMODE(g); StaticOrder S; S.init(M, D, G, bx);
            fill_tables_res<256>(lds, S, modl + 5 * 1024, layer < 3 ? gsA + (layer + 1) * 5 * 1024 : (const GAS float*)nullptr, tid); EpiRes<false> E{X, XN, rs_next, layer < 3}; gemm_phase<EpiRes<false>, ARowMajor, StaticOrder>(lds, g, S, E, wave);
            if (layer < 3 && bx >= 192) { sw_mix_job(ws, mods, layer + 1, (bx - 192) * 8 + wave, (G - 192) * 8, lane); sw_ffn_job(ws, mods, layer + 1, (bx - 192) * 8 + wave, (G - 192) * 8, lane); } }
        SEAM();
    }
    if (IN_PH) { PH_PTRS();
        const GAS float* gf = inp(lds, 29);
        for (int row = gw; row < M; row += 3 * NGW) {
            f32x4 v[3][4];
#pragma unroll
            for (int rr = 0; rr < 3; ++rr)
#pragma unroll
                for (int q = 0; q < 4; ++q) v[rr][q] = ((const GAS f32x4*)(X + (size_t)(row + rr * NGW) * D) + lane)[64 * q];
            f32x4 gq[4];
#pragma unroll
            for (int q = 0; q < 4; ++q) gq[q] = *(const GAS f32x4*)(gf + 256 * q + 4 * lane);
#pragma unroll
            for (int rr = 0; rr < 3; ++rr) { float t = 0.f;
#pragma unroll
                for (int q = 0; q < 4; ++q) t += (v[rr][q][0] * v[rr][q][0] + v[rr][q][1] * v[rr][q][1]) + (v[rr][q][2] * v[rr][q][2] + v[rr][q][3] * v[rr][q][3]);
                t = wave_sum(t); const float r0 = rsq_f(t * (1.0f / D) + EPS);
                GAS f32x4* xr = (GAS f32x4*)(X + (size_t)(row + rr * NGW) * D) + lane;
#pragma unroll
                for (int q = 0; q < 4; ++q) xr[64 * q] = v[rr][q] * r0 * gq[q]; }
        }
    }
    ++ph;
#undef IN_PH
#undef SEAM
}

static bool launch(void* const* d_in, float* out, unsigned char* ws, int lo, int hi, hipStream_t stream, int mode = 0) {
    static int grid = 0;
    if (grid == 0) {
        int dev = 0, cus = 0, per_cu = 0;
        if (hipGetDevice(&dev) != hipSuccess || hipDeviceGetAttribute(&cus, hipDeviceAttributeMultiprocessorCount, dev) != hipSuccess) { grid = -1; return false; }
        if (hipFuncSetAttribute((const void*)fwd, hipFuncAttributeMaxDynamicSharedMemorySize, LDS_BYTES) != hipSuccess) { fprintf(stderr, "hipFuncSetAttribute failed\n"); grid = -1; return false; }
        if (hipOccupancyMaxActiveBlocksPerMultiprocessor(&per_cu, (const void*)fwd, 512, LDS_BYTES) != hipSuccess || per_cu < 1) { fprintf(stderr, "occupancy query: %d\n", per_cu); (void)hipGetLastError(); per_cu = 1; }
        grid = cus;
    }
    if (grid < 0) return false;
    Args a{};
    for (int i = 0; i < 30; ++i) a.in[i] = (const float*)d_in[i];
    a.out = out; a.ws = ws; a.ph_lo = lo; a.ph_hi = hi; a.mode = mode;
    void* kargs[] = {&a};
    const hipError_t e = hipLaunchCooperativeKernel((const void*)fwd, dim3(grid), dim3(512), kargs, LDS_BYTES, stream);
    if (e != hipSuccess) { fprintf(stderr, "cooperative launch failed: %s (grid %d)\n", hipGetErrorString(e), grid); return false; }
    return true;
}
}
extern "C" void kernel_launch(void* const* d_in, const int* in_sizes, int n_in, void* d_out, int out_size, void* d_ws, size_t ws_size, hipStream_t stream) {
    if (n_in != 30 || ws_size < mk::WS_END) { fprintf(stderr, "kernel_launch: unexpected n_in %d / ws %zu\n", n_in, ws_size); return; }
    (void)hipMemsetAsync((char*)d_ws + mk::WS_CTL, 0, mk::CTL_BYTES, stream);
    mk::launch(d_in, (float*)d_out, (unsigned char*)d_ws, 0, 23, stream);
}
```

Before: 1.747 ms.

## Defer weight conversion and layer-1 SSM table build into side blocks of later phases

Stops converting every weight matrix in the prologue. Only the layer-0 SSM tables and the weights needed first are built up front. The remaining transposes, the second SSM layer's kernel tables and the per-layer modulation jobs are spread across the idle side blocks (bx>=192) of later GEMM phases, so the serial prologue overlaps with compute. ssm_build is also restructured: a register-tiled 4x4 outer-product computes the kernel table in place of the per-e sync loop, and the build is split into two parts. The risks are ordering hazards, since each deferred conversion must finish before its consumer phase, and extra load on the side blocks.

New measurement: 1.765 ms. Within noise of the previous version (+1.0%).

```diff
diff --git a/kernel.hip b/kernel.hip
--- a/kernel.hip
+++ b/kernel.hip
@@ -30,7 +30,7 @@
     return x * rcp_f(1.0f + __builtin_amdgcn_exp2f(x * t));
 }
 __device__ __forceinline__ float sigmoid_f(float x) { return rcp_f(1.0f + __builtin_amdgcn_exp2f(x * -1.4426950408889634f)); }
-__device__ __forceinline__ int lane_id() { return (int)__builtin_amdgcn_mbcnt_hi(~0u, __builtin_amdgcn_mbcnt_lo(~0u, 0u)); }
+__device__ __forceinline__ int lane_id() { int r; asm volatile("v_mbcnt_lo_u32_b32 %0, -1, 0\n\tv_mbcnt_hi_u32_b32 %0, -1, %0" : "=v"(r)); return r; }
 __device__ __forceinline__ int cond_of_pm(int pm) { return pm < 32 ? 0 : 1 + ((pm - 32) >> 2); }
 __device__ __forceinline__ int cond_of_row(int row) { return row < MP ? 0 : 1 + ((row - MP) >> 10); }
 
@@ -448,7 +448,12 @@
     asm volatile("s_waitcnt lgkmcnt(0)" ::: "memory");
 }
 
-__device__ __forceinline__ void ssm_build(const Args& a, int j, int g, LAS unsigned char* lds, GAS unsigned char* ws, int tid) {
+__device__ __forceinline__ void ssm_build(const Args& a, int j, int g, int part, LAS unsigned char* lds, GAS unsigned char* ws, int tid) {
+#ifdef MK_RANGE
+    const int PMODE = a.mode;
+#else
+    constexpr int PMODE = 0;
+#endif
     LAS float* PR = (LAS float*)lds;
     LAS float* PI = PR + 2 * 17 * 64;
     LAS float* BR = PI + 2 * 17 * 64;
@@ -461,37 +466,57 @@
     const GAS float* lam_re = inp(lds, 13); const GAS float* lam_im = inp(lds, 14); const GAS float* log_dt = inp(lds, 15);
     const GAS float* b_re = inp(lds, 16); const GAS float* b_im = inp(lds, 17); const GAS float* c_re = inp(lds, 18); const GAS float* c_im = inp(lds, 19); const GAS float* dsk = inp(lds, 20);
     __syncthreads();
+    LAS float* FR = WR; LAS float* FI = WR + 128; LAS float* DSK = WR + 256;
+    if (tid >= 128 && tid < 144) DSK[tid - 128] = dsk[j * 1024 + g * 16 + tid - 128];
     if (tid < 128) {
         const int k = tid >> 6, n = tid & 63, pidx = (j * 2 + k) * 64 + g;
         const float dt = expf(log_dt[pidx]);
         const float lr = lam_re[pidx * 64 + n], li = lam_im[pidx * 64 + n];
-        for (int e = 0; e <= 16; ++e) { const float mag = expf((float)e * lr * dt); float sn, cs; sincosf((float)e * (li * dt), &sn, &cs); PR[(k * 17 + e) * 64 + n] = mag * cs; PI[(k * 17 + e) * 64 + n] = mag * sn; }
-        const float mag = expf(lr * dt); const float abr = mag * cosf(li * dt), abi = mag * sinf(li * dt);
+        const float mag = expf(lr * dt); float sn, cs; sincosf(li * dt, &sn, &cs); const float abr = mag * cs, abi = mag * sn;
         const float den = lr * lr + li * li;
         const float nr = (abr - 1.0f) * lr + abi * li, ni = -(abr - 1.0f) * li + abi * lr;
-        const float fr = nr / den, fi = ni / den;
-        for (int p = 0; p < 16; ++p) { const float br = b_re[((size_t)pidx * 64 + n) * 16 + p], bi = b_im[((size_t)pidx * 64 + n) * 16 + p];
-            BR[(k * 64 + n) * 16 + p] = fr * br - fi * bi; BI[(k * 64 + n) * 16 + p] = fr * bi + fi * br; }
-        GAS float* lamT = (GAS float*)(ws + TAB_LAMT) + (((size_t)j * 64 + g) * 2 + k) * 128;
-        lamT[2 * n] = PR[(k * 17 + 16) * 64 + n]; lamT[2 * n + 1] = PI[(k * 17 + 16) * 64 + n];
-    }
-    for (int i = tid; i < 2048; i += 512) { const int k = i >> 10, r = i & 1023; const size_t o = ((size_t)(j * 2 + k) * 64 + g) * 1024 + r; CR[i] = c_re[o]; CI[i] = c_im[o]; }
-    __syncthreads();
-    {
-        const int k = tid >> 8, po = (tid >> 4) & 15, pi = tid & 15;
-        for (int e = 0; e < 16; ++e) {
-            for (int i = tid; i < 2048; i += 512) { const int kk = i >> 10, n = (i >> 4) & 63; const float pr = PR[(kk * 17 + e) * 64 + n], pim = PI[(kk * 17 + e) * 64 + n];
-                WR[i] = pr * BR[i] - pim * BI[i]; WI[i] = pr * BI[i] + pim * BR[i]; }
-            __syncthreads();
-            float s = 0.f;
-#pragma unroll 8
-            for (int n = 0; n < 64; ++n) s += CR[(k * 16 + po) * 64 + n] * WR[(k * 64 + n) * 16 + pi] - CI[(k * 16 + po) * 64 + n] * WI[(k * 64 + n) * 16 + pi];
-            KT[((k * 16 + e) * 16 + po) * 16 + pi] = s;
-            __syncthreads();
+        FR[tid] = nr / den; FI[tid] = ni / den;
+    }
+#pragma unroll 1
+    for (int i = tid; i < 2 * 17 * 64; i += 512) {
+        const int k = i / (17 * 64), e = (i >> 6) % 17, n = i & 63, pidx = (j * 2 + k) * 64 + g;
+        const float dt = expf(log_dt[pidx]); const float lr = lam_re[pidx * 64 + n], li = lam_im[pidx * 64 + n];
+        const float mag = expf((float)e * lr * dt); float sn, cs; sincosf((float)e * (li * dt), &sn, &cs); PR[i] = mag * cs; PI[i] = mag * sn; }
+    for (int i = tid; i < 2048; i += 512) { const int k = i >> 10, po = (i >> 6) & 15, n = i & 63; const size_t o = ((size_t)(j * 2 + k) * 64 + g) * 1024 + (i & 1023);
+        CR[(k * 64 + n) * 16 + po] = c_re[o]; CI[(k * 64 + n) * 16 + po] = c_im[o]; }
+    __syncthreads();
+    for (int i = tid; i < 2048; i += 512) { const int kn = i >> 4; const size_t o = ((size_t)(j * 2 + (kn >> 6)) * 64 + g) * 1024 + (i & 1023);
+        const float br = b_re[o], bi = b_im[o], fr = FR[kn], fi = FI[kn]; BR[i] = fr * br - fi * bi; BI[i] = fr * bi + fi * br; }
+    if (part == 1 && tid < 128) { const int k = tid >> 6, n = tid & 63; GAS float* lamT = (GAS float*)(ws + TAB_LAMT) + (((size_t)j * 64 + g) * 2 + k) * 128;
+        lamT[2 * n] = PR[(k * 17 + 16) * 64 + n]; lamT[2 * n + 1] = PI[(k * 17 + 16) * 64 + n]; }
+    __syncthreads();
+    if (part == 0 && PMODE != 6) {
+        const int e = tid >> 5, k = (tid >> 4) & 1, po4 = (tid >> 2) & 3, pi4 = tid & 3;
+        float acc[4][4];
+#pragma unroll
+        for (int x = 0; x < 4; ++x)
+#pragma unroll
+            for (int y = 0; y < 4; ++y) acc[x][y] = 0.f;
+#pragma unroll 2
+        for (int n = 0; n < 64; ++n) {
+            const float pr = PR[(k * 17 + e) * 64 + n], pim = PI[(k * 17 + e) * 64 + n];
+            const f32x4 br = *(const LAS f32x4*)(BR + (k * 64 + n) * 16 + 4 * pi4), bi = *(const LAS f32x4*)(BI + (k * 64 + n) * 16 + 4 * pi4);
+            const f32x4 cr = *(const LAS f32x4*)(CR + (k * 64 + n) * 16 + 4 * po4), ci = *(const LAS f32x4*)(CI + (k * 64 + n) * 16 + 4 * po4);
+            const f32x4 wr = br * pr - bi * pim, wi = bi * pr + br * pim;
+#pragma unroll
+            for (int x = 0; x < 4; ++x)
+#pragma unroll
+                for (int y = 0; y < 4; ++y) acc[x][y] += cr[x] * wr[y] - ci[x] * wi[y];
         }
-    }
+#pragma unroll
+        for (int x = 0; x < 4; ++x) *(LAS f32x4*)(KT + ((k * 16 + e) * 16 + 4 * po4 + x) * 16 + 4 * pi4) = (f32x4){acc[x][0], acc[x][1], acc[x][2], acc[x][3]};
+    }
+    __syncthreads();
     GAS bf16_t* BtY = (GAS bf16_t*)(ws + WS_BTY) + ((size_t)j * 64 + g) * 256 * 512;
     GAS bf16_t* BtS = (GAS bf16_t*)(ws + WS_BTS) + ((size_t)j * 64 + g) * 256 * 256;
+    if (part == 0) {
+    if (PMODE != 7)
+#pragma unroll 1
     for (int pc = tid; pc < 256 * 32; pc += 512) {
         const int row = pc >> 5, kc = (pc & 31) * 8, t = row >> 4, po = row & 15, s = kc >> 4, pi0 = kc & 15;
         float v[8];
@@ -499,21 +524,24 @@
         for (int q = 0; q < 8; ++q) { const int pi = pi0 + q; float x = 0.f;
             if (s <= t) x += KT[((0 * 16 + (t - s)) * 16 + po) * 16 + pi];
             if (s >= t) x += KT[((1 * 16 + (s - t)) * 16 + po) * 16 + pi];
-            if (s == t && pi == po) x += dsk[j * 1024 + g * 16 + po];
+            if (s == t && pi == po) x += DSK[po];
             v[q] = x; }
         u32x4 o; o.x = pk2(v[0], v[1]); o.y = pk2(v[2], v[3]); o.z = pk2(v[4], v[5]); o.w = pk2(v[6], v[7]);
         *(GAS u32x4*)(BtY + (size_t)row * 512 + kc) = o;
     }
+    if (PMODE != 8)
+#pragma unroll 1
     for (int pc = tid; pc < 256 * 32; pc += 512) {
         const int row = pc >> 5, kc = (pc & 31) * 8, t = row >> 4, po = row & 15, k = kc >> 7, ri = (kc >> 6) & 1, n0 = kc & 63;
         const int e = k == 0 ? t + 1 : 16 - t;
         float v[8];
 #pragma unroll
-        for (int q = 0; q < 8; ++q) { const int n = n0 + q; const float cr = CR[(k * 16 + po) * 64 + n], cim = CI[(k * 16 + po) * 64 + n], pr = PR[(k * 17 + e) * 64 + n], pim = PI[(k * 17 + e) * 64 + n];
+        for (int q = 0; q < 8; ++q) { const int n = n0 + q; const float cr = CR[(k * 64 + n) * 16 + po], cim = CI[(k * 64 + n) * 16 + po], pr = PR[(k * 17 + e) * 64 + n], pim = PI[(k * 17 + e) * 64 + n];
             v[q] = ri == 0 ? (cr * pr - cim * pim) : -(cr * pim + cim * pr); }
         u32x4 o; o.x = pk2(v[0], v[1]); o.y = pk2(v[2], v[3]); o.z = pk2(v[4], v[5]); o.w = pk2(v[6], v[7]);
         *(GAS u32x4*)(BtY + (size_t)row * 512 + 256 + kc) = o;
     }
+    } else {
     for (int pc = tid; pc < 256 * 32; pc += 512) {
         const int row = pc >> 5, kc = (pc & 31) * 8, k = row >> 7, ri = (row >> 6) & 1, n = row & 63, s = kc >> 4, pi0 = kc & 15;
         const int e = k == 0 ? 15 - s : s;
@@ -523,6 +551,7 @@
         for (int q = 0; q < 8; ++q) { const float br = BR[(k * 64 + n) * 16 + pi0 + q], bi = BI[(k * 64 + n) * 16 + pi0 + q]; v[q] = ri == 0 ? (pr * br - pim * bi) : (pr * bi + pim * br); }
         u32x4 o; o.x = pk2(v[0], v[1]); o.y = pk2(v[2], v[3]); o.z = pk2(v[4], v[5]); o.w = pk2(v[6], v[7]);
         *(GAS u32x4*)(BtS + (size_t)row * 256 + kc) = o;
+    }
     }
     __syncthreads();
 }
@@ -616,6 +645,22 @@
     sw_job(mods, l, 3, (const GAS bf16_t*)(ws + WS_W1) + (size_t)l * D * FF, 4096, (GAS float*)(ws + TAB_SWB) + l * 5 * 4096, 4096, wv, nw, lane);
 }
 
+
+constexpr int I_W1 = 2048, I_W2 = 2048, I_SI = 512, I_SO = 1024, I_GI = 2048, I_GO = 1024, I_CI = 1536, I_CO = 512;
+constexpr int IT_W1 = 0, IT_W2 = 4 * I_W1, IT_SI = IT_W2 + 4 * I_W2, IT_SO = IT_SI + 2 * I_SI, IT_GI = IT_SO + 2 * I_SO, IT_GO = IT_GI + I_GI, IT_CI = IT_GO + I_GO, IT_CO = IT_CI + I_CI, IT_END = IT_CO + I_CO;
+__device__ __forceinline__ void convert_items(const LAS unsigned char* lds, GAS unsigned char* ws, LAS float* scr, int first, int count, int wv, int nw, int lane) {
+    for (int it = first + wv; it < first + count; it += nw) {
+        int r = it;
+        if (r < IT_W2) { const int l = r / I_W1; transpose_item<0>(inp(lds, 10) + (size_t)l * D * FF, D, FF, (GAS bf16_t*)(ws + WS_W1) + (size_t)l * D * FF, scr, r % I_W1, lane); continue; } r -= IT_W2;
+        if (r < 4 * I_W2) { const int l = r / I_W2; transpose_item<0>(inp(lds, 11) + (size_t)l * D * FF, FF, D, (GAS bf16_t*)(ws + WS_W2) + (size_t)l * D * FF, scr, r % I_W2, lane); continue; } r -= 4 * I_W2;
+        if (r < 2 * I_SI) { const int l = r / I_SI; transpose_item<0>(inp(lds, 12) + (size_t)l * D * D, D, D, (GAS bf16_t*)(ws + WS_SWIN) + (size_t)l * D * D, scr, r % I_SI, lane); continue; } r -= 2 * I_SI;
+        if (r < 2 * I_SO) { const int l = r / I_SO; transpose_item<1>(inp(lds, 21) + (size_t)l * D * 2048, D, 2048, (GAS bf16_t*)(ws + WS_SWOUT) + (size_t)l * D * 2048, scr, r % I_SO, lane); continue; } r -= 2 * I_SO;
+        if (r < I_GI) { transpose_item<0>(inp(lds, 22), D, 4096, (GAS bf16_t*)(ws + WS_GWIN), scr, r, lane); continue; } r -= I_GI;
+        if (r < I_GO) { transpose_item<0>(inp(lds, 25), 2048, D, (GAS bf16_t*)(ws + WS_GWOUT), scr, r, lane); continue; } r -= I_GO;
+        if (r < I_CI) { transpose_item<0>(inp(lds, 26), D, 3072, (GAS bf16_t*)(ws + WS_CWIN), scr, r, lane); continue; } r -= I_CI;
+        transpose_item<0>(inp(lds, 28), D, D, (GAS bf16_t*)(ws + WS_CWOUT), scr, r, lane);
+    }
+}
 constexpr int NPH = 28;
 #ifdef MK_RANGE
 #define GMODE(g) g.mode = args.mode
@@ -659,34 +704,19 @@
 #define PH_LAYER() const GAS float* rs_mix = rowss + (size_t)(2 * layer) * M * 32; GAS float* rs_ffn = rowss + (size_t)(2 * layer + 1) * M * 32; GAS float* rs_next = rowss + (size_t)((2 * layer + 2) & 7) * M * 32; \
     const GAS float* modl = mods + (size_t)layer * 5 * 6144; (void)rs_mix; (void)rs_ffn; (void)rs_next; (void)modl;
 
+#define SIDE_IDS() const int swv = (bx - 192) * 8 + wave, snw = (G - 192) * 8; LAS float* scr = (LAS float*)(lds + wave * 16384); (void)scr; (void)swv; (void)snw
     if (IN_PH) { PH_PTRS();
-        const bool ssm_blk = bx < 128 && G == 256;
-        if (G == 256) { if (bx < 128) ssm_build(args, bx >> 6, bx & 63, lds, ws, tid); else for (int t = bx - 128; t < 192; t += 128) mods_task(args, mods, lds, t, tid); }
-        else { for (int t = bx; t < 128; t += G) ssm_build(args, t >> 6, t & 63, lds, ws, tid); for (int t = bx; t < 192; t += G) mods_task(args, mods, lds, t, tid); }
+#ifdef MK_RANGE
+        const int pm_ = args.mode;
+#else
+        constexpr int pm_ = 0;
+#endif
+        if (bx < 128) { if (pm_ != 2) ssm_build(args, 0, bx & 63, bx >> 6, lds, ws, tid); } else { if (pm_ != 3) for (int t = bx - 128; t < 192; t += 128) mods_task(args, mods, lds, t, tid); }
         __syncthreads();
-        LAS float* scr = (LAS float*)(lds + wave * 16384);
-        constexpr int I_W1 = 2048, I_W2 = 2048, I_SI = 512, I_SO = 1024, I_GI = 2048, I_GO = 1024, I_CI = 1536, I_CO = 512;
-        constexpr int NT = 4 * I_W1 + 4 * I_W2 + 2 * I_SI + 2 * I_SO + I_GI + I_GO + I_CI + I_CO;
-        const int nvw = G == 256 ? 3072 : NGW;
-        const int vid0 = G == 256 ? (ssm_blk ? bx * 8 + wave : 1024 + ((bx - 128) * 8 + wave) * 2) : bx * 8 + wave;
-        for (int rep = 0; rep < ((G == 256 && !ssm_blk) ? 2 : 1); ++rep)
-        for (int it = vid0 + rep; it < NT; it += nvw) {
-            int r = it;
-            if (r < 4 * I_W1) { const int l = r / I_W1; transpose_item<0>(inp(lds, 10) + (size_t)l * D * FF, D, FF, (GAS bf16_t*)(ws + WS_W1) + (size_t)l * D * FF, scr, r % I_W1, lane); continue; } r -= 4 * I_W1;
-            if (r < 4 * I_W2) { const int l = r / I_W2; transpose_item<0>(inp(lds, 11) + (size_t)l * D * FF, FF, D, (GAS bf16_t*)(ws + WS_W2) + (size_t)l * D * FF, scr, r % I_W2, lane); continue; } r -= 4 * I_W2;
-            if (r < 2 * I_SI) { const int l = r / I_SI; transpose_item<0>(inp(lds, 12) + (size_t)l * D * D, D, D, (GAS bf16_t*)(ws + WS_SWIN) + (size_t)l * D * D, scr, r % I_SI, lane); continue; } r -= 2 * I_SI;
-            if (r < 2 * I_SO) { const int l = r / I_SO; transpose_item<1>(inp(lds, 21) + (size_t)l * D * 2048, D, 2048, (GAS bf16_t*)(ws + WS_SWOUT) + (size_t)l * D * 2048, scr, r % I_SO, lane); continue; } r -= 2 * I_SO;
-            if (r < I_GI) { transpose_item<0>(inp(lds, 22), D, 4096, (GAS bf16_t*)(ws + WS_GWIN), scr, r, lane); continue; } r -= I_GI;
-            if (r < I_GO) { transpose_item<0>(inp(lds, 25), 2048, D, (GAS bf16_t*)(ws + WS_GWOUT), scr, r, lane); continue; } r -= I_GO;
-            if (r < I_CI) { transpose_item<0>(inp(lds, 26), D, 3072, (GAS bf16_t*)(ws + WS_CWIN), scr, r, lane); continue; } r -= I_CI;
-            transpose_item<0>(inp(lds, 28), D, D, (GAS bf16_t*)(ws + WS_CWOUT), scr, r, lane);
-        }
-        {
-            const GAS float* s = inp(lds, 23); GAS bf16_t* d = (GAS bf16_t*)(ws + WS_GWS);
-            for (int i = (gw * 64 + lane) * 8; i < 16 * 128 * 128; i += NGW * 64 * 8) { const f32x4 a0 = *(const GAS f32x4*)(s + i), a1 = *(const GAS f32x4*)(s + i + 4);
-                u32x4 o; o.x = pk2(a0[0], a0[1]); o.y = pk2(a0[2], a0[3]); o.z = pk2(a1[0], a1[1]); o.w = pk2(a1[2], a1[3]); *(GAS u32x4*)(d + i) = o; }
-        }
-        for (int row = gw; row < M; row += NGW) xinit_row(lds, X, row, lane);
+        if (bx >= 128 && pm_ != 4) { LAS float* scr = (LAS float*)(lds + wave * 16384); const int wv = (bx - 128) * 8 + wave, nw = (G - 128) * 8;
+            convert_items(lds, ws, scr, IT_W1, I_W1, wv, nw, lane); convert_items(lds, ws, scr, IT_W2, I_W2, wv, nw, lane);
+            convert_items(lds, ws, scr, IT_SI, I_SI, wv, nw, lane); convert_items(lds, ws, scr, IT_SO, I_SO, wv, nw, lane); }
+        if (pm_ != 5 && bx >= 64) for (int row = (bx - 64) * 8 + wave; row < M; row += (G - 64) * 8) xinit_row(lds, X, row, lane);
     }
     SEAM();
     if (IN_PH) { PH_PTRS();
@@ -723,7 +753,7 @@
         if (kind == 0) {
             if (IN_PH) { PH_PTRS(); PH_LAYER(); Gemm g = gemm_rowmajor(XN, D, (const GAS bf16_t*)(ws + WS_SWIN) + (size_t)j * D * D, D, D); GMODE(g); StaticOrder S; S.init(M, D, G, bx);
                 fill_tables_in(lds, S, rs_mix, swA + layer * 5 * 4096, 1024, tid); EpiU E{UgS}; gemm_phase<EpiU, ARowMajor, StaticOrder>(lds, g, S, E, wave);
-                if (layer == 0 && bx >= 192) sw_ffn_job(ws, mods, 0, (bx - 192) * 8 + wave, (G - 192) * 8, lane); }
+                if (bx >= 192) { SIDE_IDS(); sw_ffn_job(ws, mods, layer, swv, snw, lane); if (layer == 0) convert_items(lds, ws, scr, IT_GI, I_GI, swv, snw, lane); } }
             SEAM();
             if (IN_PH) { PH_PTRS(); PH_LAYER(); SsmOrder S{G, bx};
                 { Gemm g = gemm_rowmajor(UgS, 512, (const GAS bf16_t*)(ws + WS_BTS) + (size_t)j * 64 * 256 * 256, 256, 256); GMODE(g);
@@ -731,7 +761,11 @@
                   gemm_phase<EpiScan, ARowMajor, SsmOrder>(lds, g, S, E, wave); }
                 asm volatile("s_waitcnt vmcnt(0)" ::: "memory"); __syncthreads(); __builtin_amdgcn_fence(__ATOMIC_ACQUIRE, "agent"); asm volatile("s_waitcnt vmcnt(0)" ::: "memory"); __syncthreads();
                 { Gemm g = gemm_rowmajor(UgS, 512, (const GAS bf16_t*)(ws + WS_BTY) + (size_t)j * 64 * 256 * 512, 512, 512); GMODE(g);
-                  EpiY E{Zg}; gemm_phase<EpiY, ARowMajor, SsmOrder>(lds, g, S, E, wave); } }
+                  EpiY E{Zg}; gemm_phase<EpiY, ARowMajor, SsmOrder>(lds, g, S, E, wave); }
+                if (layer == 0 && bx >= 192) { SIDE_IDS(); convert_items(lds, ws, scr, IT_GO, I_GO + I_CI + I_CO, swv, snw, lane);
+                    const GAS float* s_ = inp(lds, 23); GAS bf16_t* d_ = (GAS bf16_t*)(ws + WS_GWS);
+                    for (int i = (swv * 64 + lane) * 8; i < 16 * 128 * 128; i += snw * 64 * 8) { const f32x4 a0 = *(const GAS f32x4*)(s_ + i), a1 = *(const GAS f32x4*)(s_ + i + 4);
+                        u32x4 o; o.x = pk2(a0[0], a0[1]); o.y = pk2(a0[2], a0[3]); o.z = pk2(a1[0], a1[1]); o.w = pk2(a1[2], a1[3]); *(GAS u32x4*)(d_ + i) = o; } } }
             SEAM();
             if (IN_PH) { PH_PTRS(); PH_LAYER(); Gemm g = gemm_groupchunk(Zg, (const GAS bf16_t*)(ws + WS_SWOUT) + (size_t)j * D * 2048, D, D); GMODE(g); StaticOrder S; S.init(M, 2048, G, bx);
                 fill_tables_res<128>(lds, S, modl + 2 * 1024, gsB + layer * 5 * 1024, tid); EpiRes<true> E{X, XN, rs_ffn, true}; gemm_phase<EpiRes<true>, AGroupChunk, StaticOrder>(lds, g, S, E, wave); }
@@ -787,7 +821,8 @@
             }
             SEAM();
             if (IN_PH) { PH_PTRS(); PH_LAYER(); Gemm g = gemm_rowmajor(A2, 2048, (const GAS bf16_t*)(ws + WS_GWOUT), 2048, 2048); GMODE(g); StaticOrder S; S.init(M, D, G, bx);
-                fill_tables_res<256>(lds, S, modl + 2 * 1024, gsB + layer * 5 * 1024, tid); EpiRes<false> E{X, XN, rs_ffn, true}; gemm_phase<EpiRes<false>, ARowMajor, StaticOrder>(lds, g, S, E, wave); }
+                fill_tables_res<256>(lds, S, modl + 2 * 1024, gsB + layer * 5 * 1024, tid); EpiRes<false> E{X, XN, rs_ffn, true}; gemm_phase<EpiRes<false>, ARowMajor, StaticOrder>(lds, g, S, E, wave);
+                if (bx >= 192) { SIDE_IDS(); sw_ffn_job(ws, mods, 1, swv, snw, lane); convert_items(lds, ws, scr, IT_W1 + 2 * I_W1, I_W1, swv, snw, lane); ssm_build(args, 1, bx - 192, 1, lds, ws, tid); } }
             SEAM();
         } else {
             if (IN_PH) { PH_PTRS(); PH_LAYER(); Gemm g = gemm_rowmajor(XN, D, (const GAS bf16_t*)(ws + WS_CWIN), D, D); GMODE(g); StaticOrder S; S.init(M, 3072, G, bx);
@@ -824,7 +859,12 @@
         SEAM();
         if (IN_PH) { PH_PTRS(); PH_LAYER(); Gemm g = gemm_rowmajor(Hb, FF, (const GAS bf16_t*)(ws + WS_W2) + (size_t)layer * D * FF, FF, FF); GMODE(g); StaticOrder S; S.init(M, D, G, bx);
             fill_tables_res<256>(lds, S, modl + 5 * 1024, layer < 3 ? gsA + (layer + 1) * 5 * 1024 : (const GAS float*)nullptr, tid); EpiRes<false> E{X, XN, rs_next, layer < 3}; gemm_phase<EpiRes<false>, ARowMajor, StaticOrder>(lds, g, S, E, wave);
-            if (layer < 3 && bx >= 192) { sw_mix_job(ws, mods, layer + 1, (bx - 192) * 8 + wave, (G - 192) * 8, lane); sw_ffn_job(ws, mods, layer + 1, (bx - 192) * 8 + wave, (G - 192) * 8, lane); } }
+            if (layer < 3 && bx >= 192) { SIDE_IDS();
+                if (layer == 0) { convert_items(lds, ws, scr, IT_W1 + 1 * I_W1, I_W1, swv, snw, lane); convert_items(lds, ws, scr, IT_W2 + 1 * I_W2, I_W2, swv, snw, lane); sw_mix_job(ws, mods, 1, swv, snw, lane); }
+                else if (layer == 1) { convert_items(lds, ws, scr, IT_W2 + 2 * I_W2, I_W2, swv, snw, lane); convert_items(lds, ws, scr, IT_SI + I_SI, I_SI, swv, snw, lane); convert_items(lds, ws, scr, IT_SO + I_SO, I_SO, swv, snw, lane);
+                    sw_mix_job(ws, mods, 2, swv, snw, lane); sw_ffn_job(ws, mods, 2, swv, snw, lane); }
+                else { ssm_build(args, 1, bx - 192, 0, lds, ws, tid);
+                    convert_items(lds, ws, scr, IT_W1 + 3 * I_W1, I_W1, swv, snw, lane); convert_items(lds, ws, scr, IT_W2 + 3 * I_W2, I_W2, swv, snw, lane); sw_mix_job(ws, mods, 3, swv, snw, lane); } } }
         SEAM();
     }
     if (IN_PH) { PH_PTRS();
```
